# Kernel optimization log

Measured on AMD Instinct MI355X. Metric: run time of the kernel, lower is better.

## Reference

```python
"""Hybrid diffusion / flow-matching backbone: DEPTH post-norm (DeepNorm) layers over an un-noised
context prefix plus a flattened latent grid, with adaLN shift/scale/gate conditioning.

Even layers: one combined input projection feeding two parallel head groups,
  A = centred short gated convolution (4 channel groups, 256 ch) and
  B = bidirectional RWKV-7 time mixing (12 heads x 64),
  concatenated into one output projection.
Odd layers: one combined input projection feeding
  C = differential attention with 2-D axial rotary on latent tokens (6 heads, q/k 2x64, v 128) and
  D = chunked spatial-gating MLP (4 groups x 64 ch, 128-position chunks),
  concatenated into one output projection.
Every layer: expert-choice routed SwiGLU mixture (16 experts, capacity 2n/16 per routed set).

Inputs:  x (BATCH, SEQ, D_MODEL), c (BATCH, D_MODEL), ctx (BATCH, CTX_LEN, D_MODEL), c_ctx (D_MODEL,), parameters.
Output:  latent stream (BATCH, SEQ, D_MODEL).
"""
import math
import jax, jax.numpy as jnp
from jax import lax

D_MODEL = 1024
BATCH = 4
SEQ = 8192
DEPTH = 4

GRID_W = 64
CTX_LEN = 256
N_EVEN = (DEPTH + 1) // 2
N_ODD = DEPTH // 2

D_CONV = 256
CONV_WIDTH = 3
RWKV_HEADS = 12
RWKV_HD = 64
D_RWKV = RWKV_HEADS * RWKV_HD
LORA_DECAY = 64
LORA_A = 64
LORA_G = 128
RWKV_COLS = 3 * D_RWKV + 2 * LORA_DECAY + 2 * LORA_A + LORA_G
D_IN_EVEN = 3 * D_CONV + RWKV_COLS
DECAY_SCALE = math.exp(-0.5)
GN_EPS = 64e-5
DIFF_HEADS = 6
DIFF_HD = 64
DIFF_VD = 2 * DIFF_HD
D_DIFF = DIFF_HEADS * DIFF_VD
AXIS_DIM = DIFF_HD // 2
ROPE_BASE = 10000.0
Q_BLOCK = 128
GMLP_GROUPS = 4
D_GMLP = 256
GMLP_GD = D_GMLP // GMLP_GROUPS
GMLP_CHUNK = 128
D_IN_ODD = 3 * D_DIFF + 2 * D_GMLP
N_EXPERTS = 16
EC_FACTOR = 2
D_EXPERT = 2048
ALPHA = (2.0 * DEPTH) ** 0.25
BETA = (8.0 * DEPTH) ** -0.25
LN_EPS = 1e-5
RMS_EPS = 1e-5


def layer_norm(x, g, b, eps=LN_EPS):
    xf = x.astype(jnp.float32)
    mu = jnp.mean(xf, axis=-1, keepdims=True)
    var = jnp.mean(jnp.square(xf - mu), axis=-1, keepdims=True)
    return ((xf - mu) * lax.rsqrt(var + eps)).astype(x.dtype) * g + b


def rms_norm(x, g):
    xf = x.astype(jnp.float32)
    return (xf * lax.rsqrt(jnp.mean(jnp.square(xf), axis=-1, keepdims=True) + RMS_EPS)).astype(x.dtype) * g


def shift_prev(u):
    return jnp.pad(u, ((0, 0), (1, 0), (0, 0)))[:, :-1]


def shift_next(u):
    return jnp.pad(u, ((0, 0), (0, 1), (0, 0)))[:, 1:]


def short_conv_mixer(p, conv_w):
    """p (B,T,3*D_CONV) -> (B,T,D_CONV): Bg * conv3(Cg * xin), centred depthwise width-3 conv."""
    bg, cg, xin = jnp.split(p, 3, axis=-1)
    u = cg * xin
    return bg * (conv_w[0] * shift_prev(u) + conv_w[1] * u + conv_w[2] * shift_next(u))


def rwkv_features(p, shift_mu, decay_up, decay_0, a_up, a_0, g_up, k_xi, k_alpha):
    """p (B,T,RWKV_COLS) -> r,kk,v (B,T,H,K); w,a,k_rep (B,T,2,H,K) per direction; g (B,T,D_RWKV)."""
    B, T, _ = p.shape
    H, K = RWKV_HEADS, RWKV_HD
    p = p + shift_mu * (0.5 * (shift_prev(p) + shift_next(p)) - p)
    r, k, v, dd, da, dg = jnp.split(
        p, [D_RWKV, 2 * D_RWKV, 3 * D_RWKV, 3 * D_RWKV + 2 * LORA_DECAY,
            3 * D_RWKV + 2 * LORA_DECAY + 2 * LORA_A], axis=-1)
    dd = dd.reshape(B, T, 2, LORA_DECAY)
    da = da.reshape(B, T, 2, LORA_A)
    w = jnp.exp(-DECAY_SCALE * jax.nn.sigmoid(decay_0 + jnp.einsum("btdr,drc->btdc", jnp.tanh(dd), decay_up)))
    a = jax.nn.sigmoid(a_0 + jnp.einsum("btdr,drc->btdc", da, a_up))
    g = jax.nn.sigmoid(dg) @ g_up
    kk = (k * k_xi).reshape(B, T, H, K)
    kk = kk * lax.rsqrt(jnp.sum(jnp.square(kk.astype(jnp.float32)), axis=-1, keepdims=True) + 1e-12).astype(kk.dtype)
    w = w.reshape(B, T, 2, H, K)
    a = a.reshape(B, T, 2, H, K)
    k_rep = k.reshape(B, T, 1, H, K) * (1.0 + (a - 1.0) * k_alpha.reshape(H, K))
    return (r.reshape(B, T, H, K), w, kk, a, k_rep, v.reshape(B, T, H, K), g)


def wkv_scan(s0, feats, d, reverse):
    """Generalised delta-rule scan of direction d. s0 (B,H,V,K) float32 -> (final state, y (B,T,H,V))."""
    r, w, kk, a, k_rep, v, _ = feats

    def step(s, inp):
        r_t, w_t, kk_t, a_t, k_t, v_t = inp
        sa = jnp.einsum("bhvk,bhk->bhv", s, kk_t)
        s = (s * w_t[:, :, None, :] - sa[..., None] * (kk_t * a_t)[:, :, None, :]
             + v_t[..., None] * k_t[:, :, None, :])
        return s, jnp.einsum("bhvk,bhk->bhv", s, r_t)

    xs = tuple(jnp.swapaxes(z, 0, 1).astype(jnp.float32)
               for z in (r, w[:, :, d], kk, a[:, :, d], k_rep[:, :, d], v))
    s_final, ys = lax.scan(step, s0, xs, reverse=reverse)
    return s_final, jnp.swapaxes(ys, 0, 1)


def rwkv_output(y, feats, r_bonus, gn_g, gn_b):
    r, _, _, _, k_rep, v, g = feats
    B, T = r.shape[:2]
    H, K = RWKV_HEADS, RWKV_HD
    yn = layer_norm(y.astype(r.dtype), gn_g.reshape(H, K), gn_b.reshape(H, K), eps=GN_EPS)
    bonus = jnp.sum(r * jnp.mean(k_rep, axis=2) * r_bonus.reshape(H, K), axis=-1, keepdims=True) * v
    return g * (yn + bonus).reshape(B, T, D_RWKV)


def rwkv_mixer(pc, px, shift_mu, decay_up, decay_0, a_up, a_0, g_up, k_xi, k_alpha,
               r_bonus, gn_g, gn_b, ctx_out):
    fc = rwkv_features(pc, shift_mu, decay_up, decay_0, a_up, a_0, g_up, k_xi, k_alpha)
    fx = rwkv_features(px, shift_mu, decay_up, decay_0, a_up, a_0, g_up, k_xi, k_alpha)
    B = px.shape[0]
    y_c, y_x = [], []
    for d, rev in ((0, False), (1, True)):
        s0 = jnp.zeros((B, RWKV_HEADS, RWKV_HD, RWKV_HD), jnp.float32)
        s_ctx, yc_d = wkv_scan(s0, fc, d, rev)
        _, yx_d = wkv_scan(s_ctx, fx, d, rev)
        y_c.append(yc_d)
        y_x.append(yx_d)
    out_x = rwkv_output(y_x[0] + y_x[1], fx, r_bonus, gn_g, gn_b)
    out_c = rwkv_output(y_c[0] + y_c[1], fc, r_bonus, gn_g, gn_b) if ctx_out else None
    return out_c, out_x


def even_mixer(hc, hx, w_in, w_out, conv_w, shift_mu, decay_up, decay_0, a_up, a_0, g_up,
               k_xi, k_alpha, r_bonus, gn_g, gn_b, ctx_out):
    px = hx @ w_in
    pc = hc @ (w_in if ctx_out else w_in[:, 3 * D_CONV:])
    rw_c_in = pc[..., 3 * D_CONV:] if ctx_out else pc
    rw_c, rw_x = rwkv_mixer(rw_c_in, px[..., 3 * D_CONV:], shift_mu, decay_up, decay_0, a_up, a_0,
                            g_up, k_xi, k_alpha, r_bonus, gn_g, gn_b, ctx_out)
    yx = jnp.concatenate([short_conv_mixer(px[..., :3 * D_CONV], conv_w), rw_x], axis=-1) @ w_out
    yc = None
    if ctx_out:
        yc = jnp.concatenate([short_conv_mixer(pc[..., :3 * D_CONV], conv_w), rw_c], axis=-1) @ w_out
    return yc, yx


def axial_rope_tables(T):
    rows = T // GRID_W
    row = jnp.repeat(jnp.arange(rows), GRID_W).astype(jnp.float32)
    col = jnp.tile(jnp.arange(GRID_W), rows).astype(jnp.float32)
    inv = ROPE_BASE ** (-jnp.arange(0, AXIS_DIM, 2, dtype=jnp.float32) / AXIS_DIM)
    ang_r = row[:, None] * inv
    ang_c = col[:, None] * inv
    return jnp.cos(ang_r), jnp.sin(ang_r), jnp.cos(ang_c), jnp.sin(ang_c)


def rotate(x, cos, sin):
    x1, x2 = jnp.split(x, 2, axis=-1)
    cos = cos[None, :, None, None, :].astype(x.dtype)
    sin = sin[None, :, None, None, :].astype(x.dtype)
    return jnp.concatenate([x1 * cos - x2 * sin, x1 * sin + x2 * cos], axis=-1)


def axial_rope(x, tables):
    cr, sr, cc, sc = tables
    return jnp.concatenate([rotate(x[..., :AXIS_DIM], cr, sr), rotate(x[..., AXIS_DIM:], cc, sc)], axis=-1)


def diff_attn(q, k, v, lam):
    """q (B,H,2,Q,dh), k (B,H,2,L,dh), v (B,H,L,2dh) -> (B,H,Q,2dh)."""
    s = jnp.einsum("bhmqd,bhmkd->bhmqk", q, k).astype(jnp.float32) * (DIFF_HD ** -0.5)
    p = jax.nn.softmax(s, axis=-1)
    pd = (p[:, :, 0] - lam * p[:, :, 1]).astype(v.dtype)
    return jnp.einsum("bhqk,bhkv->bhqv", pd, v)


def diff_attention_mixer(qc, kc, vc, qx, kx, vx, lam_q1, lam_k1, lam_q2, lam_k2, subln_g, lam_init):
    B, T, _ = qx.shape
    tables = axial_rope_tables(T)

    def split_qk(z):
        return z.reshape(B, z.shape[1], DIFF_HEADS, 2, DIFF_HD)

    def to_bhm(z):
        return jnp.transpose(z, (0, 2, 3, 1, 4))

    def v_heads(z):
        return jnp.transpose(z.reshape(B, z.shape[1], DIFF_HEADS, DIFF_VD), (0, 2, 1, 3))

    def head_norm(o):
        return (rms_norm(o, subln_g) * (1.0 - lam_init)).reshape(B, o.shape[1], D_DIFF)

    lam = (jnp.exp(jnp.sum(lam_q1 * lam_k1).astype(jnp.float32))
           - jnp.exp(jnp.sum(lam_q2 * lam_k2).astype(jnp.float32)) + lam_init)
    kc_h, vc_h = to_bhm(split_qk(kc)), v_heads(vc)
    qx_h = to_bhm(axial_rope(split_qk(qx), tables))
    k_all = jnp.concatenate([kc_h, to_bhm(axial_rope(split_qk(kx), tables))], axis=3)
    v_all = jnp.concatenate([vc_h, v_heads(vx)], axis=2)
    nb = T // Q_BLOCK
    q_blocks = jnp.moveaxis(qx_h.reshape(B, DIFF_HEADS, 2, nb, Q_BLOCK, DIFF_HD), 3, 0)
    o_blocks = lax.map(lambda qb: diff_attn(qb, k_all, v_all, lam), q_blocks)
    out_x = head_norm(jnp.transpose(o_blocks, (1, 0, 3, 2, 4)).reshape(B, T, DIFF_HEADS, DIFF_VD))
    out_c = None
    if qc is not None:
        o_c = diff_attn(to_bhm(split_qk(qc)), kc_h, vc_h, lam)
        out_c = head_norm(jnp.transpose(o_c, (0, 2, 1, 3)))
    return out_c, out_x


def chunk_gmlp(p, ln_g, ln_b, ws, bs):
    """p (B,T,2*D_GMLP) -> (B,T,D_GMLP): u * (W_s v + b) within 128-position chunks, per channel group."""
    B, T, _ = p.shape
    u, v = jnp.split(jax.nn.gelu(p, approximate=False), 2, axis=-1)
    v = layer_norm(v, ln_g, ln_b).reshape(B, T // GMLP_CHUNK, GMLP_CHUNK, GMLP_GROUPS, GMLP_GD)
    mixed = jnp.einsum("gpq,bnqgc->bnpgc", ws, v) + jnp.transpose(bs)[None, None, :, :, None]
    return u * mixed.reshape(B, T, D_GMLP)


def odd_mixer(hc, hx, w_in, w_out, lam_q1, lam_k1, lam_q2, lam_k2, subln_g,
              gmlp_ln_g, gmlp_ln_b, gmlp_ws, gmlp_bs, lam_init, ctx_out):
    px = hx @ w_in
    qx, kx, vx, gx = jnp.split(px, [D_DIFF, 2 * D_DIFF, 3 * D_DIFF], axis=-1)
    if ctx_out:
        qc, kc, vc, gc = jnp.split(hc @ w_in, [D_DIFF, 2 * D_DIFF, 3 * D_DIFF], axis=-1)
    else:
        kc, vc = jnp.split(hc @ w_in[:, D_DIFF:3 * D_DIFF], 2, axis=-1)
        qc, gc = None, None
    att_c, att_x = diff_attention_mixer(qc, kc, vc, qx, kx, vx, lam_q1, lam_k1, lam_q2, lam_k2,
                                        subln_g, lam_init)
    yx = jnp.concatenate([att_x, chunk_gmlp(gx, gmlp_ln_g, gmlp_ln_b, gmlp_ws, gmlp_bs)], axis=-1) @ w_out
    yc = None
    if ctx_out:
        yc = jnp.concatenate([att_c, chunk_gmlp(gc, gmlp_ln_g, gmlp_ln_b, gmlp_ws, gmlp_bs)], axis=-1) @ w_out
    return yc, yx


def expert_choice_ffn(h, w_router, w_e1, w_e3, w_e2):
    """h (B,T,D): each sample's set of T tokens is routed on its own; expert e picks top-C tokens."""
    B, T, _ = h.shape
    cap = EC_FACTOR * T // N_EXPERTS
    aff = jax.nn.softmax(jnp.einsum("btd,de->bte", h, w_router).astype(jnp.float32), axis=-1)
    gate, idx = lax.top_k(jnp.swapaxes(aff, 1, 2), cap)
    b_idx = jnp.arange(B)[:, None, None]
    xs = h[b_idx, idx]
    hid = jax.nn.silu(jnp.einsum("becd,edf->becf", xs, w_e1)) * jnp.einsum("becd,edf->becf", xs, w_e3)
    ye = jnp.einsum("becf,efd->becd", hid, w_e2) * gate[..., None].astype(h.dtype)
    return jnp.zeros_like(h).at[b_idx, idx].add(ye)


def setup_inputs(seed: int = 0) -> dict:
    key = jax.random.key(seed)
    D = D_MODEL
    specs = [
        ("x", (BATCH, SEQ, D), "n", 0.0, 1.0),
        ("c", (BATCH, D), "n", 0.0, 1.0),
        ("ctx", (BATCH, CTX_LEN, D), "n", 0.0, 1.0),
        ("c_ctx", (D,), "n", 0.0, 1.0),
        ("w_mod", (DEPTH, D, 6 * D), "n", 0.0, 0.5 * D ** -0.5),
        ("b_mod", (DEPTH, 6 * D), "n", 0.0, 0.02),
        ("ln_g", (DEPTH, 2, D), "n", 1.0, 0.02),
        ("ln_b", (DEPTH, 2, D), "n", 0.0, 0.02),
        ("even_w_in", (N_EVEN, D, D_IN_EVEN), "n", 0.0, D ** -0.5),
        ("even_w_out", (N_EVEN, D_CONV + D_RWKV, D), "n", 0.0, BETA * (D_CONV + D_RWKV) ** -0.5),
        ("conv_w", (N_EVEN, CONV_WIDTH, D_CONV), "n", 0.0, CONV_WIDTH ** -0.5),
        ("shift_mu", (N_EVEN, RWKV_COLS), "u", 0.0, 1.0),
        ("decay_up", (N_EVEN, 2, LORA_DECAY, D_RWKV), "n", 0.0, 0.1 * LORA_DECAY ** -0.5),
        ("decay_0", (N_EVEN, 2, D_RWKV), "n", 0.0, 1.0),
        ("a_up", (N_EVEN, 2, LORA_A, D_RWKV), "n", 0.0, 0.5 * LORA_A ** -0.5),
        ("a_0", (N_EVEN, 2, D_RWKV), "n", 0.0, 1.0),
        ("g_up", (N_EVEN, LORA_G, D_RWKV), "n", 0.0, LORA_G ** -0.5),
        ("k_xi", (N_EVEN, D_RWKV), "n", 0.85, 0.05),
        ("k_alpha", (N_EVEN, D_RWKV), "n", 1.0, 0.05),
        ("r_bonus", (N_EVEN, D_RWKV), "n", 0.0, 0.1),
        ("gn_g", (N_EVEN, D_RWKV), "n", 1.0, 0.02),
        ("gn_b", (N_EVEN, D_RWKV), "n", 0.0, 0.02),
        ("odd_w_in", (N_ODD, D, D_IN_ODD), "n", 0.0, D ** -0.5),
        ("odd_w_out", (N_ODD, D_DIFF + D_GMLP, D), "n", 0.0, BETA * (D_DIFF + D_GMLP) ** -0.5),
        ("lam_q1", (N_ODD, DIFF_HD), "n", 0.0, 0.1),
        ("lam_k1", (N_ODD, DIFF_HD), "n", 0.0, 0.1),
        ("lam_q2", (N_ODD, DIFF_HD), "n", 0.0, 0.1),
        ("lam_k2", (N_ODD, DIFF_HD), "n", 0.0, 0.1),
        ("subln_g", (N_ODD, DIFF_VD), "n", 1.0, 0.02),
        ("gmlp_ln_g", (N_ODD, D_GMLP), "n", 1.0, 0.02),
        ("gmlp_ln_b", (N_ODD, D_GMLP), "n", 0.0, 0.02),
        ("gmlp_ws", (N_ODD, GMLP_GROUPS, GMLP_CHUNK, GMLP_CHUNK), "n", 0.0, 0.5 * GMLP_CHUNK ** -0.5),
        ("gmlp_bs", (N_ODD, GMLP_GROUPS, GMLP_CHUNK), "n", 1.0, 0.1),
        ("w_router", (DEPTH, D, N_EXPERTS), "n", 0.0, D ** -0.5),
        ("w_e1", (DEPTH, N_EXPERTS, D, D_EXPERT), "n", 0.0, D ** -0.5),
        ("w_e3", (DEPTH, N_EXPERTS, D, D_EXPERT), "n", 0.0, D ** -0.5),
        ("w_e2", (DEPTH, N_EXPERTS, D_EXPERT, D), "n", 0.0, BETA * D_EXPERT ** -0.5),
    ]
    keys = jax.random.split(key, len(specs))
    out = {}
    for i, (name, shape, kind, centre, scale) in enumerate(specs):
        if kind == "u":
            sample = jax.random.uniform(keys[i], shape, jnp.float32)
        else:
            sample = jax.random.normal(keys[i], shape, jnp.float32)
        out[name] = centre + scale * sample
    return out


def reference(x, c, ctx, c_ctx, w_mod, b_mod, ln_g, ln_b, even_w_in, even_w_out, conv_w, shift_mu,
              decay_up, decay_0, a_up, a_0, g_up, k_xi, k_alpha, r_bonus, gn_g, gn_b,
              odd_w_in, odd_w_out, lam_q1, lam_k1, lam_q2, lam_k2, subln_g, gmlp_ln_g, gmlp_ln_b,
              gmlp_ws, gmlp_bs, w_router, w_e1, w_e3, w_e2):
    for l in range(DEPTH):
        ctx_out = l < DEPTH - 1
        i = l // 2
        mod_x = jax.nn.silu(c) @ w_mod[l] + b_mod[l]
        mod_c = jax.nn.silu(c_ctx) @ w_mod[l] + b_mod[l]
        sh_m, sc_m, g_m, sh_f, sc_f, g_f = jnp.split(mod_x[:, None, :], 6, axis=-1)
        csh_m, csc_m, cg_m, csh_f, csc_f, cg_f = jnp.split(mod_c, 6)
        hx = x * (1.0 + sc_m) + sh_m
        hc = ctx * (1.0 + csc_m) + csh_m
        if l % 2 == 0:
            yc, yx = even_mixer(hc, hx, even_w_in[i], even_w_out[i], conv_w[i], shift_mu[i],
                                decay_up[i], decay_0[i], a_up[i], a_0[i], g_up[i], k_xi[i],
                                k_alpha[i], r_bonus[i], gn_g[i], gn_b[i], ctx_out)
        else:
            lam_init = 0.8 - 0.6 * math.exp(-0.3 * l)
            yc, yx = odd_mixer(hc, hx, odd_w_in[i], odd_w_out[i], lam_q1[i], lam_k1[i], lam_q2[i],
                               lam_k2[i], subln_g[i], gmlp_ln_g[i], gmlp_ln_b[i], gmlp_ws[i],
                               gmlp_bs[i], lam_init, ctx_out)
        x = layer_norm(ALPHA * x + g_m * yx, ln_g[l, 0], ln_b[l, 0])
        x = layer_norm(ALPHA * x + g_f * expert_choice_ffn(x * (1.0 + sc_f) + sh_f, w_router[l],
                                                           w_e1[l], w_e3[l], w_e2[l]),
                       ln_g[l, 1], ln_b[l, 1])
        if ctx_out:
            ctx = layer_norm(ALPHA * ctx + cg_m * yc, ln_g[l, 0], ln_b[l, 0])
            ctx = layer_norm(ALPHA * ctx + cg_f * expert_choice_ffn(ctx * (1.0 + csc_f) + csh_f, w_router[l],
                                                                    w_e1[l], w_e3[l], w_e2[l]),
                             ln_g[l, 1], ln_b[l, 1])
    return x
```

## Files before the change

kernel.hip:

```cpp
#include <hip/hip_runtime.h>
#include <cstdio>
#include <cstdint>
#include <cmath>

#ifndef MK_MULTI
#define MK_MULTI 0
#endif
#ifndef CHUNKED_SCAN
#define CHUNKED_SCAN 1
#endif

#define GAS __attribute__((address_space(1)))
#define LAS __attribute__((address_space(3)))
typedef unsigned short bf16_t;
typedef short bf16x8 __attribute__((ext_vector_type(8)));
typedef float f32x4 __attribute__((ext_vector_type(4)));
typedef float f32x2 __attribute__((ext_vector_type(2)));
typedef float f32x16 __attribute__((ext_vector_type(16)));
typedef unsigned u32x4 __attribute__((ext_vector_type(4)));
typedef unsigned u32x2 __attribute__((ext_vector_type(2)));
typedef __bf16 bf16x2_t __attribute__((ext_vector_type(2)));

constexpr int NB = 4, TT = 8192, DM = 1024, NLAT = NB * TT, CTXL = 256, NCTX = NB * CTXL, MROWS = NLAT + NCTX;
constexpr int DEPTH = 4;
constexpr int D_CONV = 256, RW_H = 12, RW_K = 64, D_RWKV = 768, RWKV_COLS = 2688, D_IN_EVEN = 3456, D_IN_EVEN_PAD = 3584;
constexpr int D_DIFF = 768, D_GMLP = 256, D_IN_ODD = 2816;
constexpr int NEXP = 16, D_EXP = 2048, CAP_L = 1024, CAP_C = 32, ESLOTS = 4352;
constexpr int P_LD = 3584;
constexpr int LORA_K = 384, LORA_N = 3840;
constexpr int LKEYS = CTXL + TT;
constexpr float ALPHA_DN = 1.6817928305074290f;
constexpr float DECAY_SCALE = 0.6065306597126334f;
constexpr float GN_EPS = 64e-5f, LN_EPS = 1e-5f, RMS_EPS = 1e-5f;
constexpr float QSCALE = 0.125f * 1.4426950408889634f;

constexpr size_t al256(size_t x) { return (x + 255) & ~(size_t)255; }
constexpr size_t WS_CTL = 0;
constexpr size_t CTL_BYTES = 65536;
constexpr size_t WS_MOD = WS_CTL + CTL_BYTES;
constexpr size_t WS_ROPE = WS_MOD + al256((size_t)DEPTH * 5 * 6144 * 4);
constexpr size_t WS_WIN = WS_ROPE + 32768;
constexpr size_t WS_WOUT = WS_WIN + (size_t)D_IN_EVEN_PAD * DM * 2;
constexpr size_t WS_WLORA = WS_WOUT + (size_t)DM * DM * 2;
constexpr size_t WS_WE13 = WS_WLORA + (size_t)LORA_N * LORA_K * 2;
constexpr size_t WE13_BYTES = (size_t)NEXP * 4096 * DM * 2, WE2_BYTES = (size_t)NEXP * DM * D_EXP * 2;
constexpr size_t WS_WE2 = WS_WE13 + 2 * WE13_BYTES;
constexpr size_t WS_X = WS_WE2 + 2 * WE2_BYTES;
constexpr size_t WS_H = WS_X + (size_t)MROWS * DM * 4;
constexpr size_t WS_A2 = WS_H + (size_t)MROWS * DM * 2;
constexpr size_t WS_P = WS_A2 + (size_t)MROWS * DM * 2;
constexpr size_t WS_AFF = WS_P + (size_t)MROWS * P_LD * 2;
constexpr size_t WS_SLOT = WS_AFF + (size_t)MROWS * 16 * 4;
constexpr size_t WS_IDX = WS_SLOT + (size_t)MROWS * 16 * 4;
constexpr size_t WS_GATE = WS_IDX + al256((size_t)NEXP * ESLOTS * 4);
constexpr size_t WS_R2 = WS_GATE + al256((size_t)NEXP * ESLOTS * 4);
constexpr int SC_REC = 1408, SC_ROW = 12 * SC_REC, SC_W = 0, SC_R = 512, SC_KK = 640, SC_V = 768, SC_B = 896, SC_KR = 1024;
constexpr size_t WS_SCN = WS_R2;
constexpr size_t WS_G = WS_SCN + (size_t)MROWS * SC_ROW;
constexpr size_t WS_LIN = WS_G + (size_t)MROWS * 768 * 2;
constexpr int CS_L = 64, CS_NCH = LKEYS / CS_L, CS_UNITS = NB * RW_H * 2;
constexpr size_t WS_CHK = WS_LIN + (size_t)MROWS * 384 * 2;
constexpr size_t WS_EVEN_END = WS_CHK + (size_t)CS_UNITS * CS_NCH * 32768;
constexpr size_t WS_Y = WS_P;
constexpr size_t WS_Q = WS_R2;
constexpr size_t WS_KA = WS_Q + (size_t)MROWS * 768 * 2;
constexpr size_t WS_VT = WS_KA + (size_t)NB * LKEYS * 768 * 2;
constexpr size_t WS_HID = WS_R2;
constexpr size_t WS_YE = WS_HID + (size_t)NEXP * ESLOTS * D_EXP * 2;
constexpr size_t WS_END = WS_EVEN_END;
static_assert(WS_END <= (size_t)2147483648ull, "workspace over 2 GiB");
static_assert((size_t)2 * MROWS * 768 * 4 <= (size_t)MROWS * P_LD * 2, "Y aliases P");
static_assert(WS_YE + (size_t)NEXP * ESLOTS * DM * 2 <= WS_END, "moe region");

constexpr int LDS_BYTES = 147456;
constexpr int LDS_MISC = 140 * 1024;
constexpr int LDS_PTAB = LDS_MISC + 256;
constexpr int NWAVES = 8, NTHR = 512;

__device__ __forceinline__ unsigned f2bf(float f) { unsigned u = __float_as_uint(f); return (u + 0x7fffu + ((u >> 16) & 1u)) >> 16; }
__device__ __forceinline__ unsigned pk2(float lo, float hi) { f32x2 v = {lo, hi}; bf16x2_t b = __builtin_convertvector(v, bf16x2_t); return __builtin_bit_cast(unsigned, b); }
__device__ __forceinline__ float bflo(unsigned u) { return __uint_as_float(u << 16); }
__device__ __forceinline__ float bfhi(unsigned u) { return __uint_as_float(u & 0xffff0000u); }
__device__ __forceinline__ float bf2f(bf16_t b) { return __uint_as_float((unsigned)b << 16); }
__device__ __forceinline__ float sigmoidf_(float x) { return 1.f / (1.f + __expf(-x)); }
__device__ __forceinline__ float wave_sum(float v) {
#pragma unroll
    for (int o = 1; o < 64; o <<= 1) v += __shfl_xor(v, o);
    return v;
}
__device__ __forceinline__ float sum16(float v) {
#pragma unroll
    for (int o = 1; o < 16; o <<= 1) v += __shfl_xor(v, o);
    return v;
}
__device__ __forceinline__ f32x4 ld4bf_(const void* p) { const u32x2 u = *(const u32x2*)p; return (f32x4){bflo(u.x), bfhi(u.x), bflo(u.y), bfhi(u.y)}; }
__device__ __forceinline__ void st4bf_(void* p, f32x4 v) { u32x2 o; o.x = pk2(v[0], v[1]); o.y = pk2(v[2], v[3]); *(u32x2*)p = o; }
__device__ __forceinline__ float max3f(float a, float b, float c) { float r; asm("v_max3_f32 %0, %1, %2, %3" : "=v"(r) : "v"(a), "v"(b), "v"(c)); return r; }
__device__ __forceinline__ int crow(int r, int hi) { return (r & 3) + 8 * (r >> 2) + 4 * hi; }
__device__ __forceinline__ float gelu_erf(float x) { return 0.5f * x * (1.f + erff(x * 0.70710678118654752f)); }

#define XB_TMO      128
#define XB_XCNT(j)  (256  + 64 * (j))
#define XB_XSUB(j)  (1280 + 64 * (j))
#define XB_XGEN(j)  (2304 + 64 * (j))
#define XB_TOP      3328
#define XB_TOPGEN   3392
#define XCD_BAR_WORDS 3456
#define XB_SPIN_CAP (1u << 20)

__device__ __forceinline__ unsigned xb_ld(unsigned* p)              { return __hip_atomic_load(p, __ATOMIC_RELAXED, __HIP_MEMORY_SCOPE_AGENT); }
__device__ __forceinline__ unsigned xb_add(unsigned* p, unsigned v) { return __hip_atomic_fetch_add(p, v, __ATOMIC_RELAXED, __HIP_MEMORY_SCOPE_AGENT); }
__device__ __forceinline__ unsigned xb_xcc_id() { return (unsigned)__builtin_amdgcn_s_getreg((3 << 11) | 20) & 0xFu; }
#define XB_SPIN(cond, bar) do { unsigned _sp = 0; while (cond) { __builtin_amdgcn_s_sleep(1); \
    if ((++_sp & 255u) == 0u) { if (xb_ld(&(bar)[XB_TMO])) break; if (_sp > XB_SPIN_CAP) { atomicAdd(&(bar)[XB_TMO], 1u); break; } } } } while (0)

struct XcdBarrier { unsigned* bar; unsigned x; volatile LAS unsigned* st; };

__device__ __forceinline__ XcdBarrier xcd_barrier_post(unsigned* bar, volatile LAS unsigned* st) {
    XcdBarrier b; b.bar = bar; b.x = xb_xcc_id(); b.st = st;
    if (threadIdx.x == 0) (void)xb_add(&bar[XB_XCNT(b.x)], 1u);
    return b;
}
__device__ __forceinline__ void xcd_barrier_complete(unsigned* bar, unsigned x, unsigned& nloc, unsigned& nx) {
    const unsigned G = gridDim.x * gridDim.y * gridDim.z;
    unsigned sum, cnt, mine, sp = 0u;
    for (;;) {
        sum = 0u; cnt = 0u; mine = 0u;
#pragma unroll
        for (unsigned j = 0; j < 16; ++j) { const unsigned c = xb_ld(&bar[XB_XCNT(j)]); sum += c; cnt += (c > 0u) ? 1u : 0u; mine = (j == x) ? c : mine; }
        if (sum == G) break;
        __builtin_amdgcn_s_sleep(1);
        if ((++sp & 255u) == 0u) { if (xb_ld(&bar[XB_TMO])) break; if (sp > XB_SPIN_CAP) { atomicAdd(&bar[XB_TMO], 1u); break; } }
    }
    nloc = mine > 0u ? mine : 1u; nx = cnt > 0u ? cnt : 1u;
}
__device__ __forceinline__ void xcd_barrier(const XcdBarrier& b) {
    asm volatile("s_waitcnt vmcnt(0)" ::: "memory");
    __syncthreads();
    if (threadIdx.x == 0) {
        unsigned* bar = b.bar;
        __builtin_amdgcn_s_waitcnt(0);
        unsigned nloc = b.st[0], nx = b.st[1];
        if (nloc == 0u) { xcd_barrier_complete(bar, b.x, nloc, nx); b.st[0] = nloc; b.st[1] = nx; }
        const unsigned old = xb_add(&bar[XB_XSUB(b.x)], 1u);
        const unsigned gen = old / nloc;
        if (old + 1u == (gen + 1u) * nloc) {
            __builtin_amdgcn_fence(__ATOMIC_RELEASE, "agent");
            asm volatile("s_waitcnt vmcnt(0)" ::: "memory");
            const unsigned og = xb_add(&bar[XB_TOP], 1u);
            const unsigned tg = og / nx;
            if (og + 1u == (tg + 1u) * nx) xb_add(&bar[XB_TOPGEN], 1u);
            else XB_SPIN(xb_ld(&bar[XB_TOPGEN]) == tg, bar);
            __builtin_amdgcn_fence(__ATOMIC_ACQUIRE, "agent");
            xb_add(&bar[XB_XGEN(b.x)], 1u);
            asm volatile("s_waitcnt vmcnt(0)" ::: "memory");
        } else {
            XB_SPIN(xb_ld(&bar[XB_XGEN(b.x)]) == gen, bar);
            __builtin_amdgcn_fence(__ATOMIC_ACQUIRE, "agent");
            asm volatile("s_waitcnt vmcnt(0)" ::: "memory");
        }
    }
    __syncthreads();
}

namespace pg8 {
constexpr int BM = 256, BK = 64, HALF = 128, HTB = HALF * BK * 2, STAGE_BYTES = 8 * HTB, NXCD = 8, WGM = 8;
__host__ __device__ __forceinline__ int lds_byte(int r, int c) { const int st = (r >> 4) * 2 + (c >> 5), rr = r & 15, cc = c & 31, ob = rr * 64 + cc * 2; return st * 1024 + (ob ^ (((ob >> 9) & 1) << 5)); }
__host__ __device__ __forceinline__ void stage_rc(int b, int& R, int& C) { const int st = b / 1024, sb = b % 1024, swz = sb ^ (((sb >> 9) & 1) << 5); R = (st >> 1) * 16 + swz / 64; C = (st & 1) * 32 + (swz % 64) / 2; }

struct Unit { int pm, pn; };
struct Gemm { const bf16_t* A; const bf16_t* Bt; int K; };

template <int MODE> struct Order {
    int nM, nN, nwg, G, c; const int* idx; long bstride;
    __device__ __forceinline__ void init(int nM_, int nN_, int G_, int c_, const int* idx_, long bstride_) { nM = nM_; nN = nN_; nwg = nM * nN; G = G_; c = c_; idx = idx_; bstride = bstride_; }
    __device__ __forceinline__ bool next(int i, Unit& u) const {
        const long L = (long)i * G + c; if (L >= nwg) return false;
        int wgid = (int)L; { const int q = nwg / NXCD, r = nwg % NXCD, xcd = wgid % NXCD, off = wgid / NXCD; wgid = (xcd < r ? xcd * (q + 1) : r * (q + 1) + (xcd - r) * q) + off; }
        const int nig = WGM * nN, gid = wgid / nig, fm = gid * WGM, gsz = (nM - fm) < WGM ? (nM - fm) : WGM;
        u.pm = fm + ((wgid % nig) % gsz); u.pn = (wgid % nig) / gsz; return true;
    }
    __device__ __forceinline__ unsigned arow(const Unit& u, int r) const { if (MODE == 1) return (unsigned)idx[u.pm * BM + r]; return (unsigned)(u.pm * BM + r); }
    __device__ __forceinline__ long bbase(const Unit& u, int K) const { long o = (long)u.pn * BM * K; if (MODE != 0) o += (long)(u.pm / 17) * bstride; return o; }
};

template <class Epi, class Sched>
__device__ __forceinline__ void gemm_phase(LAS unsigned char* lds, const Gemm g, const Sched& S, const Epi& E) {
    int tid = threadIdx.x; asm volatile("" : "+v"(tid));
    const int wid = __builtin_amdgcn_readfirstlane(tid >> 6), wr = wid >> 2, wc = wid & 3;
    const int K = g.K, nt = K / BK;
    unsigned voffB[2];
    { const int lane = tid & 63, fr = lane & 15, fq = lane >> 4; (void)fr; (void)fq; }
#pragma unroll
    for (int i = 0; i < 2; ++i) { int R, Cc; stage_rc(tid * 16 + i * 8192, R, Cc); voffB[i] = (unsigned)(R * K + Cc) * 2u; }
    const size_t kstep = (size_t)(BK * 2);
    const size_t hstep = (size_t)HALF * K * 2;
    const unsigned ldsw = (unsigned)wid * 1024u;
    const int aoff = lds_byte(wr * 64 + (tid & 15), ((tid & 63) >> 4) * 8), boff = lds_byte(wc * 32 + (tid & 15), ((tid & 63) >> 4) * 8);
#define PG8_SA(b, h) (((b) * 2 + (h)) * HTB)
#define PG8_SB(b, h) ((4 + (b) * 2 + (h)) * HTB)
#define PG8_STAGE(bufoff, gbase, voff) do { _Pragma("unroll") for (int _i = 0; _i < 2; ++_i) \
        __builtin_amdgcn_global_load_lds((const unsigned*)((const char*)(gbase) + (voff)[_i]), (LAS unsigned*)(lds + (bufoff) + ldsw + _i * 8192), 16, 0, 0); } while (0)
#define PG8_LDA(dst, b, h) do { _Pragma("unroll") for (int m = 0; m < 4; ++m) _Pragma("unroll") for (int k = 0; k < 2; ++k) dst[m][k] = *(const LAS bf16x8*)(lds + PG8_SA(b, h) + aoff + m * 2048 + k * 1024); } while (0)
#define PG8_LDB(dst, b, h) do { _Pragma("unroll") for (int n = 0; n < 2; ++n) _Pragma("unroll") for (int k = 0; k < 2; ++k) dst[n][k] = *(const LAS bf16x8*)(lds + PG8_SB(b, h) + boff + n * 2048 + k * 1024); } while (0)
#define PG8_MMA(ai, bj, At, Bt) do { __builtin_amdgcn_s_setprio(1); _Pragma("unroll") for (int m = 0; m < 4; ++m) _Pragma("unroll") for (int n = 0; n < 2; ++n) _Pragma("unroll") for (int k = 0; k < 2; ++k) \
        acc[ai][bj][m][n] = __builtin_amdgcn_mfma_f32_16x16x32_bf16(Bt[n][k], At[m][k], acc[ai][bj][m][n], 0, 0, 0); __builtin_amdgcn_s_setprio(0); } while (0)
#define PG8_WAIT_V(n) asm volatile("s_waitcnt vmcnt(" #n ")" ::: "memory")
#define PG8_WAIT_L(n) asm volatile("s_waitcnt lgkmcnt(" #n ")" ::: "memory")
#define PG8_BAR __builtin_amdgcn_s_barrier()
#define PG8_SCHED __builtin_amdgcn_sched_barrier(0)
#define PG8_ROWOFFS(dst, u, tq) do { _Pragma("unroll") for (int _i = 0; _i < 2; ++_i) { int _R, _C; stage_rc((tq) * 16 + _i * 8192, _R, _C); _Pragma("unroll") for (int _h = 0; _h < 2; ++_h) dst[_h][_i] = (S.arow(u, _h * HALF + _R) * (unsigned)K + (unsigned)_C) * 2u; } } while (0)
    Unit cur, nxt; int ui = 0;
    if (!S.next(0, cur)) return;
    f32x4 acc[2][2][4][2];
#pragma unroll
    for (int a = 0; a < 2; ++a)
#pragma unroll
        for (int b = 0; b < 2; ++b)
#pragma unroll
            for (int m = 0; m < 4; ++m)
#pragma unroll
                for (int n = 0; n < 2; ++n) acc[a][b][m][n] = (f32x4){0.f, 0.f, 0.f, 0.f};
    bf16x8 At[4][2], B0[2][2], B1[2][2];
    unsigned vcur[2][2];
    PG8_ROWOFFS(vcur, cur, tid);
    const char* const Ab = (const char*)g.A;
    const char* cB = (const char*)g.Bt + (size_t)S.bbase(cur, K) * 2;
    PG8_STAGE(PG8_SB(0, 0), cB, voffB); PG8_STAGE(PG8_SB(0, 1), cB + hstep, voffB); PG8_STAGE(PG8_SA(0, 0), Ab, vcur[0]); PG8_STAGE(PG8_SA(0, 1), Ab, vcur[1]);
    if (wr == 1) PG8_BAR;
    PG8_WAIT_V(2); PG8_BAR;
    PG8_STAGE(PG8_SB(1, 0), cB + kstep, voffB); PG8_STAGE(PG8_SA(1, 0), Ab + kstep, vcur[0]); PG8_STAGE(PG8_SB(1, 1), cB + hstep + kstep, voffB);
    PG8_WAIT_V(6); PG8_BAR;
    for (;;) {
        const bool has_next = S.next(ui + 1, nxt);
        const char* nB = has_next ? (const char*)g.Bt + (size_t)S.bbase(nxt, K) * 2 : cB;
        for (int t = 0; t < nt; t += 2) {
            const bool last = (t == nt - 2);
            const char* a1 = Ab + (size_t)(t + 1) * kstep;
            const char* a2 = last ? Ab : Ab + (size_t)(t + 2) * kstep; const char* b2 = last ? nB : cB + (size_t)(t + 2) * kstep;
            const char* a3 = a2 + kstep; const char* b3 = b2 + kstep;
            PG8_LDB(B0, 0, 0); PG8_LDB(B1, 0, 1); PG8_SCHED; PG8_LDA(At, 0, 0); PG8_STAGE(PG8_SA(1, 1), a1, vcur[1]);
            PG8_WAIT_V(8); PG8_WAIT_L(0); PG8_BAR; PG8_MMA(0, 0, At, B0); PG8_MMA(0, 1, At, B1); PG8_BAR; PG8_SCHED;
            if (last && has_next) { int tq = tid; asm volatile("" : "+v"(tq)); PG8_ROWOFFS(vcur, nxt, tq); }
            PG8_LDA(At, 0, 1); PG8_STAGE(PG8_SB(0, 0), b2, voffB); PG8_STAGE(PG8_SB(0, 1), b2 + hstep, voffB); PG8_STAGE(PG8_SA(0, 0), a2, vcur[0]);
            PG8_WAIT_V(8); PG8_WAIT_L(0); PG8_BAR; PG8_MMA(1, 0, At, B0); PG8_MMA(1, 1, At, B1); PG8_BAR; PG8_SCHED;
            PG8_LDB(B0, 1, 0); PG8_LDB(B1, 1, 1); PG8_SCHED; PG8_LDA(At, 1, 0); PG8_STAGE(PG8_SA(0, 1), a2, vcur[1]);
            PG8_WAIT_V(8); PG8_WAIT_L(0); PG8_BAR; PG8_MMA(0, 0, At, B0); PG8_MMA(0, 1, At, B1); PG8_BAR; PG8_SCHED;
            PG8_LDA(At, 1, 1); PG8_STAGE(PG8_SB(1, 0), b3, voffB); PG8_STAGE(PG8_SB(1, 1), b3 + hstep, voffB); PG8_STAGE(PG8_SA(1, 0), a3, vcur[0]);
            PG8_WAIT_V(8); PG8_WAIT_L(0); PG8_BAR; PG8_MMA(1, 0, At, B0); PG8_MMA(1, 1, At, B1); PG8_BAR; PG8_SCHED;
        }
        if (wr == 0) PG8_BAR;
        { int tz = tid; asm volatile("" : "+v"(tz)); const int ln = tz & 63; E(acc, cur, wr, wc, ln & 15, ln >> 4); }
        if (!has_next) break;
#pragma unroll
        for (int a = 0; a < 2; ++a)
#pragma unroll
            for (int b = 0; b < 2; ++b)
#pragma unroll
                for (int m = 0; m < 4; ++m)
#pragma unroll
                    for (int n = 0; n < 2; ++n) acc[a][b][m][n] = (f32x4){0.f, 0.f, 0.f, 0.f};
        cur = nxt; cB = nB; ++ui;
        if (wr == 1) PG8_BAR;
    }
    PG8_WAIT_V(0);
    PG8_BAR;
#undef PG8_SA
#undef PG8_SB
#undef PG8_STAGE
#undef PG8_LDA
#undef PG8_LDB
#undef PG8_MMA
#undef PG8_WAIT_V
#undef PG8_WAIT_L
#undef PG8_BAR
#undef PG8_SCHED
#undef PG8_ROWOFFS
}

#define EPI_LOOP for (int ai = 0; ai < 2; ++ai) for (int m = 0; m < 4; ++m) for (int bj = 0; bj < 2; ++bj) for (int n = 0; n < 2; ++n)
struct EpiBf16 {
    bf16_t* O; int ldc;
    __device__ __forceinline__ void operator()(const f32x4 (&acc)[2][2][4][2], const Unit& u, int wr, int wc, int fr, int fq) const {
        const int row0 = u.pm * BM + wr * 64 + fr, col0 = u.pn * BM + wc * 32 + 4 * fq;
#pragma unroll
        for (int ai = 0; ai < 2; ++ai)
#pragma unroll
            for (int m = 0; m < 4; ++m) { bf16_t* rowp = O + (size_t)(row0 + ai * HALF + m * 16) * ldc + col0;
#pragma unroll
                for (int bj = 0; bj < 2; ++bj)
#pragma unroll
                    for (int n = 0; n < 2; ++n) { const f32x4 v = acc[ai][bj][m][n]; u32x2 o; o.x = pk2(v[0], v[1]); o.y = pk2(v[2], v[3]); *(u32x2*)(rowp + bj * HALF + n * 16) = o; } }
    }
};
struct EpiOdd {
    bf16_t* P; bf16_t* Q; bf16_t* KA; const float* rope;
    __device__ __forceinline__ void operator()(const f32x4 (&acc)[2][2][4][2], const Unit& u, int wr, int wc, int fr, int fq) const {
        const int row0 = u.pm * BM + wr * 64 + fr, col0 = u.pn * BM + wc * 32 + 4 * fq;
        if (u.pn >= 6) {
#pragma unroll
            for (int ai = 0; ai < 2; ++ai)
#pragma unroll
                for (int m = 0; m < 4; ++m) { bf16_t* rowp = P + (size_t)(row0 + ai * HALF + m * 16) * P_LD + col0;
#pragma unroll
                    for (int bj = 0; bj < 2; ++bj)
#pragma unroll
                        for (int n = 0; n < 2; ++n) { const f32x4 v = acc[ai][bj][m][n]; u32x2 o; o.x = pk2(v[0], v[1]); o.y = pk2(v[2], v[3]); *(u32x2*)(rowp + bj * HALF + n * 16) = o; } }
            return;
        }
        const bool isk = u.pn >= 3, isctx = u.pm >= NLAT / BM; const int axis = wc & 1;
        const int cq = col0 - (isk ? 768 : 0);
#pragma unroll
        for (int ai = 0; ai < 2; ++ai)
#pragma unroll
            for (int m = 0; m < 4; ++m) { const int row = row0 + ai * HALF + m * 16;
                f32x4 cs = {1.f, 1.f, 1.f, 1.f}, sn = {0.f, 0.f, 0.f, 0.f}; size_t orow;
                if (!isctx) { const int t = row & (TT - 1); const int pos = axis ? 128 + (t & 63) : (t >> 6);
                    cs = *(const f32x4*)(rope + pos * 16 + 4 * fq); sn = *(const f32x4*)(rope + 192 * 16 + pos * 16 + 4 * fq);
                    orow = isk ? (size_t)(row >> 13) * LKEYS + CTXL + t : (size_t)row; }
                else { const int rc = row - NLAT; orow = isk ? (size_t)(rc >> 8) * LKEYS + (rc & 255) : (size_t)row; }
                bf16_t* op = (isk ? KA : Q) + orow * 768 + cq; const float sc = isk ? 1.f : QSCALE;
#pragma unroll
                for (int bj = 0; bj < 2; ++bj) { const f32x4 x1 = acc[ai][bj][m][0], x2 = acc[ai][bj][m][1];
                    const f32x4 o1 = (x1 * cs - x2 * sn) * sc, o2 = (x1 * sn + x2 * cs) * sc;
                    u32x2 a; a.x = pk2(o1[0], o1[1]); a.y = pk2(o1[2], o1[3]); *(u32x2*)(op + bj * HALF) = a;
                    u32x2 b; b.x = pk2(o2[0], o2[1]); b.y = pk2(o2[2], o2[3]); *(u32x2*)(op + bj * HALF + 16) = b; } }
    }
};
struct EpiRes {
    float* X; const float* modl;
    __device__ __forceinline__ void operator()(const f32x4 (&acc)[2][2][4][2], const Unit& u, int wr, int wc, int fr, int fq) const {
        const int row0 = u.pm * BM + wr * 64 + fr, col0 = u.pn * BM + wc * 32 + 4 * fq;
        const int mi = (u.pm * BM < NLAT) ? (u.pm * BM) / TT : 4;
        const float* gate = modl + mi * 6144 + 2 * DM;
        f32x4 gv[2][2];
#pragma unroll
        for (int bj = 0; bj < 2; ++bj)
#pragma unroll
            for (int n = 0; n < 2; ++n) gv[bj][n] = *(const f32x4*)(gate + col0 + bj * HALF + n * 16);
#pragma unroll
        for (int ai = 0; ai < 2; ++ai)
#pragma unroll
            for (int m = 0; m < 4; ++m) { float* rowp = X + (size_t)(row0 + ai * HALF + m * 16) * DM + col0;
#pragma unroll
                for (int bj = 0; bj < 2; ++bj)
#pragma unroll
                    for (int n = 0; n < 2; ++n) { f32x4* p = (f32x4*)(rowp + bj * HALF + n * 16); const f32x4 x = *p; *p = x * ALPHA_DN + gv[bj][n] * acc[ai][bj][m][n]; } }
    }
};
struct EpiSwiGLU {
    bf16_t* HID;
    __device__ __forceinline__ void operator()(const f32x4 (&acc)[2][2][4][2], const Unit& u, int wr, int wc, int fr, int fq) const {
        const int row0 = u.pm * BM + wr * 64 + fr, f0 = u.pn * HALF + wc * 32 + 4 * fq;
#pragma unroll
        for (int ai = 0; ai < 2; ++ai)
#pragma unroll
            for (int m = 0; m < 4; ++m) { bf16_t* rowp = HID + (size_t)(row0 + ai * HALF + m * 16) * D_EXP + f0;
#pragma unroll
                for (int n = 0; n < 2; ++n) { const f32x4 a = acc[ai][0][m][n], b = acc[ai][1][m][n]; float h[4];
#pragma unroll
                    for (int j = 0; j < 4; ++j) h[j] = a[j] / (1.f + __expf(-a[j])) * b[j];
                    u32x2 o; o.x = pk2(h[0], h[1]); o.y = pk2(h[2], h[3]); *(u32x2*)(rowp + n * 16) = o; } }
    }
};
struct EpiYE {
    bf16_t* YE; const float* gate;
    __device__ __forceinline__ void operator()(const f32x4 (&acc)[2][2][4][2], const Unit& u, int wr, int wc, int fr, int fq) const {
        const int row0 = u.pm * BM + wr * 64 + fr, col0 = u.pn * BM + wc * 32 + 4 * fq;
#pragma unroll
        for (int ai = 0; ai < 2; ++ai)
#pragma unroll
            for (int m = 0; m < 4; ++m) { const int row = row0 + ai * HALF + m * 16; const float gt = gate[row]; bf16_t* rowp = YE + (size_t)row * DM + col0;
#pragma unroll
                for (int bj = 0; bj < 2; ++bj)
#pragma unroll
                    for (int n = 0; n < 2; ++n) { const f32x4 v = acc[ai][bj][m][n] * gt; u32x2 o; o.x = pk2(v[0], v[1]); o.y = pk2(v[2], v[3]); *(u32x2*)(rowp + bj * HALF + n * 16) = o; } }
    }
};
struct EpiLora {
    unsigned char* SCN; bf16_t* G; const float* decay0; const float* a0; const float* kalpha;
    __device__ __forceinline__ void operator()(const f32x4 (&acc)[2][2][4][2], const Unit& u, int wr, int wc, int fr, int fq) const {
        const int row0 = u.pm * BM + wr * 64 + fr;
        const int seg = u.pn / 3, cb = (u.pn % 3) * BM + wc * 32 + 4 * fq;
#pragma unroll
        for (int bj = 0; bj < 2; ++bj)
#pragma unroll
            for (int n = 0; n < 2; ++n) {
                const int col = cb + bj * HALF + n * 16, head = col >> 6, kx = col & 63;
                if (seg < 2) {
                    const f32x4 d0 = *(const f32x4*)(decay0 + seg * 768 + col);
#pragma unroll
                    for (int ai = 0; ai < 2; ++ai)
#pragma unroll
                        for (int m = 0; m < 4; ++m) { const int row = row0 + ai * HALF + m * 16; f32x4 w;
#pragma unroll
                            for (int j = 0; j < 4; ++j) { const float lw = -DECAY_SCALE * sigmoidf_(d0[j] + acc[ai][bj][m][n][j]); w[j] = CHUNKED_SCAN ? lw : __expf(lw); }
                            *(f32x4*)(SCN + (size_t)(row * 12 + head) * SC_REC + SC_W + seg * 256 + kx * 4) = w; }
                } else if (seg < 4) {
                    const int d = seg - 2;
                    const f32x4 a00 = *(const f32x4*)(a0 + d * 768 + col), kal = *(const f32x4*)(kalpha + col);
#pragma unroll
                    for (int ai = 0; ai < 2; ++ai)
#pragma unroll
                        for (int m = 0; m < 4; ++m) { const int row = row0 + ai * HALF + m * 16; unsigned char* base = SCN + (size_t)(row * 12 + head) * SC_REC + kx * 2;
                            const f32x4 kk = ld4bf_(base + SC_KK); const f32x4 ks = ld4bf_(base + SC_KR + 256 * d); f32x4 bb, kr;
#pragma unroll
                            for (int j = 0; j < 4; ++j) { const float a = sigmoidf_(a00[j] + acc[ai][bj][m][n][j]); bb[j] = kk[j] * a; kr[j] = ks[j] * (1.f + (a - 1.f) * kal[j]); }
                            st4bf_(base + SC_B + 256 * d, bb); st4bf_(base + SC_KR + 256 * d, kr); }
                } else {
#pragma unroll
                    for (int ai = 0; ai < 2; ++ai)
#pragma unroll
                        for (int m = 0; m < 4; ++m) { const int row = row0 + ai * HALF + m * 16; const f32x4 v = acc[ai][bj][m][n]; u32x2 o; o.x = pk2(v[0], v[1]); o.y = pk2(v[2], v[3]);
                            *(u32x2*)(G + (size_t)row * 768 + col) = o; }
                }
            }
    }
};
}

struct Args { const float* in[37]; float* out; unsigned char* ws; int lo, hi; };
enum { I_X = 0, I_C, I_CTX, I_CCTX, I_WMOD, I_BMOD, I_LNG, I_LNB, I_EWIN, I_EWOUT, I_CONVW, I_MU, I_DUP, I_D0, I_AUP, I_A0, I_GUP, I_KXI, I_KAL, I_RBON, I_GNG, I_GNB,
       I_OWIN, I_OWOUT, I_LQ1, I_LK1, I_LQ2, I_LK2, I_SUBG, I_GLNG, I_GLNB, I_GWS, I_GBS, I_WR, I_WE1, I_WE3, I_WE2 };

struct Ctx {
    LAS unsigned char* lds;
    int tid, lane, wave, G, vcu, gw, NGW;
};
__device__ __forceinline__ void mkctx(Ctx& C, LAS unsigned char* lds) {
    int tid = threadIdx.x; asm volatile("" : "+v"(tid));
    C.lds = lds; C.tid = tid; C.lane = tid & 63; C.wave = __builtin_amdgcn_readfirstlane(tid >> 6);
    C.G = gridDim.x; { const int bx = blockIdx.x; C.vcu = (C.G % 8 == 0) ? (bx % 8) * (C.G / 8) + bx / 8 : bx; }
    C.gw = blockIdx.x * NWAVES + C.wave; C.NGW = C.G * NWAVES;
}
__device__ __forceinline__ void ldargs(Args& A, LAS unsigned char* lds) {
    LAS const u32x2* tb = (LAS const u32x2*)(lds + LDS_PTAB); asm volatile("" : "+v"(tb));
#pragma unroll
    for (int i = 0; i < 37; ++i) { const u32x2 v = tb[i]; A.in[i] = (const float*)(((unsigned long long)(unsigned)__builtin_amdgcn_readfirstlane((int)v.y) << 32) | (unsigned)__builtin_amdgcn_readfirstlane((int)v.x)); }
    { const u32x2 v = tb[37]; A.out = (float*)(((unsigned long long)(unsigned)__builtin_amdgcn_readfirstlane((int)v.y) << 32) | (unsigned)__builtin_amdgcn_readfirstlane((int)v.x)); }
    { const u32x2 v = tb[38]; A.ws = (unsigned char*)(((unsigned long long)(unsigned)__builtin_amdgcn_readfirstlane((int)v.y) << 32) | (unsigned)__builtin_amdgcn_readfirstlane((int)v.x)); }
    A.lo = 0; A.hi = 0;
}
__device__ __forceinline__ int row_mi(int row) { return row < NLAT ? (row >> 13) : 4; }

__device__ __forceinline__ void phase_init(const Ctx& C, const Args& A) {
    unsigned char* ws = A.ws;
    float* MOD = (float*)(ws + WS_MOD);
    LAS float* sv = (LAS float*)C.lds;
    LAS float* red = sv + 5 * 1024;
    for (int i = C.tid; i < 5 * 1024; i += NTHR) { const int v = i >> 10, k = i & 1023; const float c = (v < 4) ? A.in[I_C][v * DM + k] : A.in[I_CCTX][k]; sv[i] = c / (1.f + __expf(-c)); }
    __syncthreads();
    const int j = C.tid & 127, kp = C.tid >> 7;
    for (int it = blockIdx.x; it < DEPTH * 48; it += C.G) {
        const int l = it / 48, cg = it % 48, col = cg * 128 + j;
        const float* W = A.in[I_WMOD] + (size_t)l * DM * 6144 + col;
        float a0 = 0.f, a1 = 0.f, a2 = 0.f, a3 = 0.f, a4 = 0.f;
#pragma unroll 4
        for (int k = kp * 256; k < kp * 256 + 256; ++k) { const float w = W[(size_t)k * 6144]; a0 += sv[k] * w; a1 += sv[1024 + k] * w; a2 += sv[2048 + k] * w; a3 += sv[3072 + k] * w; a4 += sv[4096 + k] * w; }
        red[(kp * 5 + 0) * 128 + j] = a0; red[(kp * 5 + 1) * 128 + j] = a1; red[(kp * 5 + 2) * 128 + j] = a2; red[(kp * 5 + 3) * 128 + j] = a3; red[(kp * 5 + 4) * 128 + j] = a4;
        __syncthreads();
        for (int o = C.tid; o < 5 * 128; o += NTHR) { const int v = o >> 7, jj = o & 127; const int cc = cg * 128 + jj;
            const float s = red[(0 * 5 + v) * 128 + jj] + red[(1 * 5 + v) * 128 + jj] + red[(2 * 5 + v) * 128 + jj] + red[(3 * 5 + v) * 128 + jj];
            MOD[((size_t)l * 5 + v) * 6144 + cc] = s + A.in[I_BMOD][l * 6144 + cc]; }
        __syncthreads();
    }
    if (blockIdx.x == C.G - 1) { float* rope = (float*)(ws + WS_ROPE);
        for (int i = C.tid; i < 192 * 16; i += NTHR) { const int pos = i >> 4, j = i & 15; const float ang = (float)(pos < 128 ? pos : pos - 128) * powf(10000.f, -(float)j * (1.f / 16.f));
            rope[i] = cosf(ang); rope[192 * 16 + i] = sinf(ang); } }
    f32x4* X4 = (f32x4*)(ws + WS_X);
    const f32x4* x4 = (const f32x4*)A.in[I_X]; const f32x4* c4 = (const f32x4*)A.in[I_CTX];
    const size_t nl = (size_t)NLAT * DM / 4, nc = (size_t)NCTX * DM / 4;
    for (size_t i = (size_t)blockIdx.x * NTHR + C.tid; i < nl + nc; i += (size_t)C.G * NTHR) X4[i] = (i < nl) ? x4[i] : c4[i - nl];
}

__device__ __forceinline__ void transpose_item(const float* W, int ldw, int k0, int n0, bf16_t* WT, int ldt, int drow0, LAS float* scr, int lane) {
    { float v[64]; const float* src = W + (size_t)k0 * ldw + n0 + lane;
#pragma unroll
      for (int k = 0; k < 64; ++k) v[k] = __builtin_nontemporal_load(src + (size_t)k * ldw);
#pragma unroll
      for (int k = 0; k < 64; ++k) scr[k * 65 + lane] = v[k]; }
    asm volatile("s_waitcnt lgkmcnt(0)" ::: "memory");
    const int c = lane & 7;
#pragma unroll
    for (int j = 0; j < 8; ++j) { const int n = (lane >> 3) + 8 * j; const LAS float* s = scr + (8 * c) * 65 + n;
        u32x4 o; o.x = pk2(s[0 * 65], s[1 * 65]); o.y = pk2(s[2 * 65], s[3 * 65]); o.z = pk2(s[4 * 65], s[5 * 65]); o.w = pk2(s[6 * 65], s[7 * 65]);
        *(u32x4*)(WT + (size_t)(drow0 + n) * ldt + k0 + 8 * c) = o; }
    asm volatile("s_waitcnt lgkmcnt(0)" ::: "memory");
}
__device__ __forceinline__ void conv_items(const Ctx& C, const Args& A, int l, int gw, int NGW, bool do_in, bool do_out, bool do_exp) {
    unsigned char* ws = A.ws;
    const int i2 = l >> 1; const bool odd = (l & 1);
    LAS float* scr = (LAS float*)C.lds + C.wave * (64 * 65);
    bf16_t* WIN = (bf16_t*)(ws + WS_WIN); bf16_t* WOUT = (bf16_t*)(ws + WS_WOUT); bf16_t* WE13 = (bf16_t*)(ws + WS_WE13 + (size_t)(l & 1) * WE13_BYTES); bf16_t* WE2 = (bf16_t*)(ws + WS_WE2 + (size_t)(l & 1) * WE2_BYTES);
    const int nin = odd ? D_IN_ODD : D_IN_EVEN;
    const float* win = odd ? A.in[I_OWIN] + (size_t)i2 * DM * D_IN_ODD : A.in[I_EWIN] + (size_t)i2 * DM * D_IN_EVEN;
    const float* wout = odd ? A.in[I_OWOUT] + (size_t)i2 * DM * DM : A.in[I_EWOUT] + (size_t)i2 * DM * DM;
    const int n_in = do_in ? 16 * (nin / 64) : 0, n_out = do_out ? 16 * 16 : 0, n_e13 = do_exp ? NEXP * 2 * 16 * 32 : 0, n_e2 = do_exp ? NEXP * 32 * 16 : 0;
    const int total = n_in + n_out + n_e13 + n_e2;
    for (int it = gw; it < total; it += NGW) {
        int r = it;
        if (r < n_in) { const int nb = nin / 64, kb = r / nb, nn = r % nb; transpose_item(win, nin, kb * 64, nn * 64, WIN, DM, nn * 64, scr, C.lane); continue; } r -= n_in;
        if (r < n_out) { const int kb = r / 16, nn = r % 16; transpose_item(wout, DM, kb * 64, nn * 64, WOUT, DM, nn * 64, scr, C.lane); continue; } r -= n_out;
        if (r < n_e13) { const int e = r / 1024, q = r % 1024, mat = q / 512, q2 = q % 512, kb = q2 / 32, nn = q2 % 32;
            const float* W = (mat ? A.in[I_WE3] : A.in[I_WE1]) + ((size_t)l * NEXP + e) * DM * D_EXP;
            const int f0 = nn * 64; const int drow = (f0 >> 7) * 256 + mat * 128 + (f0 & 127);
            transpose_item(W, D_EXP, kb * 64, f0, WE13 + (size_t)e * 4096 * DM, DM, drow, scr, C.lane); continue; } r -= n_e13;
        { const int e = r / 512, q = r % 512, kb = q / 16, nn = q % 16;
            const float* W = A.in[I_WE2] + ((size_t)l * NEXP + e) * D_EXP * DM;
            transpose_item(W, DM, kb * 64, nn * 64, WE2 + (size_t)e * DM * D_EXP, D_EXP, nn * 64, scr, C.lane); }
    }
}
__device__ __forceinline__ void phase_conv(const Ctx& C, const Args& A, int l) {
    unsigned char* ws = A.ws;
    const int i2 = l >> 1; const bool odd = (l & 1);
    bf16_t* WIN = (bf16_t*)(ws + WS_WIN);
    const bool early = CHUNKED_SCAN && odd;
    conv_items(C, A, l, C.gw, C.NGW, !early, true, !early);
    if (!odd) {
        u32x4* z = (u32x4*)(WIN + (size_t)D_IN_EVEN * DM);
        for (int i = blockIdx.x * NTHR + C.tid; i < (D_IN_EVEN_PAD - D_IN_EVEN) * DM / 8; i += C.G * NTHR) z[i] = (u32x4){0u, 0u, 0u, 0u};
        bf16_t* WL = (bf16_t*)(ws + WS_WLORA);
        const float* dup = A.in[I_DUP] + (size_t)i2 * 2 * 64 * 768; const float* aup = A.in[I_AUP] + (size_t)i2 * 2 * 64 * 768; const float* gup = A.in[I_GUP] + (size_t)i2 * 128 * 768;
        for (int i = blockIdx.x * NTHR + C.tid; i < LORA_N * LORA_K; i += C.G * NTHR) {
            const int kk = i / LORA_N, n = i % LORA_N, seg = n / 768, col = n % 768; float v = 0.f;
            if (seg == 0) { if (kk < 64) v = dup[(size_t)(0 * 64 + kk) * 768 + col]; }
            else if (seg == 1) { if (kk >= 64 && kk < 128) v = dup[(size_t)(1 * 64 + kk - 64) * 768 + col]; }
            else if (seg == 2) { if (kk >= 128 && kk < 192) v = aup[(size_t)(0 * 64 + kk - 128) * 768 + col]; }
            else if (seg == 3) { if (kk >= 192 && kk < 256) v = aup[(size_t)(1 * 64 + kk - 192) * 768 + col]; }
            else { if (kk >= 256) v = gup[(size_t)(kk - 256) * 768 + col]; }
            WL[(size_t)n * LORA_K + kk] = (bf16_t)f2bf(v);
        }
    }
}

__device__ __forceinline__ void phase_modh(const Ctx& C, const Args& A, int l) {
    const float* X = (const float*)(A.ws + WS_X); bf16_t* H = (bf16_t*)(A.ws + WS_H); const float* MOD = (const float*)(A.ws + WS_MOD) + (size_t)l * 5 * 6144;
    for (int row = C.gw; row < MROWS; row += C.NGW) {
        const float* md = MOD + row_mi(row) * 6144;
#pragma unroll
        for (int j = 0; j < 4; ++j) { const int col = 4 * C.lane + 256 * j; const f32x4 x = *(const f32x4*)(X + (size_t)row * DM + col), sh = *(const f32x4*)(md + col), sc = *(const f32x4*)(md + DM + col);
            const f32x4 h = x * (sc + 1.f) + sh; u32x2 o; o.x = pk2(h[0], h[1]); o.y = pk2(h[2], h[3]); *(u32x2*)(H + (size_t)row * DM + col) = o; }
    }
}

__device__ __forceinline__ f32x4 ld4bf(const bf16_t* p) { const u32x2 u = *(const u32x2*)p; return (f32x4){bflo(u.x), bfhi(u.x), bflo(u.y), bfhi(u.y)}; }
__device__ __forceinline__ void st4bf(bf16_t* p, f32x4 v) { u32x2 o; o.x = pk2(v[0], v[1]); o.y = pk2(v[2], v[3]); *(u32x2*)p = o; }
__device__ __forceinline__ void seq_info(int row, bool& hasp, bool& hasn) {
    if (row < NLAT) { const int t = row & (TT - 1); hasp = t > 0; hasn = t < TT - 1; }
    else { const int t = (row - NLAT) & (CTXL - 1); hasp = t > 0; hasn = t < CTXL - 1; }
}
__device__ __forceinline__ void phase_ef1(const Ctx& C, const Args& A, int l) {
    const int i2 = l >> 1; unsigned char* ws = A.ws;
    const bf16_t* P = (const bf16_t*)(ws + WS_P); bf16_t* A2 = (bf16_t*)(ws + WS_A2); unsigned char* SCN = ws + WS_SCN; bf16_t* LIN = (bf16_t*)(ws + WS_LIN);
    const float* cw = A.in[I_CONVW] + (size_t)i2 * 3 * 256; const float* mu = A.in[I_MU] + (size_t)i2 * RWKV_COLS; const float* kxi = A.in[I_KXI] + (size_t)i2 * 768;
    const f32x4 z4 = {0.f, 0.f, 0.f, 0.f};
    for (int row = C.gw; row < MROWS; row += C.NGW) {
        bool hasp, hasn; seq_info(row, hasp, hasn);
        const bf16_t* p0 = P + (size_t)row * P_LD; const bf16_t* pm = p0 - P_LD; const bf16_t* pp = p0 + P_LD;
        {
            const int j4 = 4 * C.lane;
            const f32x4 bg = ld4bf(p0 + j4), u0 = ld4bf(p0 + 256 + j4) * ld4bf(p0 + 512 + j4);
            const f32x4 um = hasp ? ld4bf(pm + 256 + j4) * ld4bf(pm + 512 + j4) : z4, up = hasn ? ld4bf(pp + 256 + j4) * ld4bf(pp + 512 + j4) : z4;
            const f32x4 w0 = *(const f32x4*)(cw + j4), w1 = *(const f32x4*)(cw + 256 + j4), w2 = *(const f32x4*)(cw + 512 + j4);
            st4bf(A2 + (size_t)row * DM + j4, bg * (w0 * um + w1 * u0 + w2 * up));
        }
#pragma unroll
        for (int it = 0; it < 11; ++it) {
            const int c = it * 256 + 4 * C.lane;
            if (c < RWKV_COLS) {
                const f32x4 x0 = ld4bf(p0 + 768 + c), xm = hasp ? ld4bf(pm + 768 + c) : z4, xp = hasn ? ld4bf(pp + 768 + c) : z4, m4 = *(const f32x4*)(mu + c);
                const f32x4 ps = x0 + m4 * ((xm + xp) * 0.5f - x0);
                if (it < 3) { const int head = c >> 6, kx = c & 63; st4bf_(SCN + (size_t)(row * 12 + head) * SC_REC + SC_R + kx * 2, ps); }
                else if (it < 6) { const int c1 = c - 768, head = c1 >> 6, kx = c1 & 63; const f32x4 kv = ps * *(const f32x4*)(kxi + c1);
                    const float ss = sum16(kv[0] * kv[0] + kv[1] * kv[1] + kv[2] * kv[2] + kv[3] * kv[3]); const float rn = rsqrtf(ss + 1e-12f);
                    unsigned char* base = SCN + (size_t)(row * 12 + head) * SC_REC + kx * 2;
                    st4bf_(base + SC_KK, kv * rn); st4bf_(base + SC_KR, ps); st4bf_(base + SC_KR + 256, ps); }
                else if (it < 9) { const int c1 = c - 1536, head = c1 >> 6, kx = c1 & 63; st4bf_(SCN + (size_t)(row * 12 + head) * SC_REC + SC_V + kx * 2, ps); }
                else { const int c1 = c - 2304; f32x4 o;
                    if (c1 < 128) { o = (f32x4){tanhf(ps[0]), tanhf(ps[1]), tanhf(ps[2]), tanhf(ps[3])}; }
                    else if (c1 < 256) { o = ps; }
                    else { o = (f32x4){sigmoidf_(ps[0]), sigmoidf_(ps[1]), sigmoidf_(ps[2]), sigmoidf_(ps[3])}; }
                    st4bf(LIN + (size_t)row * LORA_K + c1, o); }
            }
        }
    }
}

__device__ __forceinline__ int scan_row(int i, int b, int d) {
    if (d == 0) return i < CTXL ? NLAT + b * CTXL + i : b * TT + (i - CTXL);
    return i < CTXL ? NLAT + b * CTXL + (CTXL - 1 - i) : b * TT + (TT - 1 - (i - CTXL));
}
__device__ __forceinline__ float red8(float v) {
    v += __uint_as_float((unsigned)__builtin_amdgcn_update_dpp(0, (int)__float_as_uint(v), 0xB1, 0xF, 0xF, true));
    v += __uint_as_float((unsigned)__builtin_amdgcn_update_dpp(0, (int)__float_as_uint(v), 0x4E, 0xF, 0xF, true));
    v += __uint_as_float((unsigned)__builtin_amdgcn_update_dpp(0, (int)__float_as_uint(v), 0x141, 0xF, 0xF, true));
    return v;
}
__device__ __forceinline__ float red16(float v) {
    v += __uint_as_float((unsigned)__builtin_amdgcn_update_dpp(0, (int)__float_as_uint(v), 0xB1, 0xF, 0xF, true));
    v += __uint_as_float((unsigned)__builtin_amdgcn_update_dpp(0, (int)__float_as_uint(v), 0x4E, 0xF, 0xF, true));
    v += __uint_as_float((unsigned)__builtin_amdgcn_update_dpp(0, (int)__float_as_uint(v), 0x141, 0xF, 0xF, true));
    v += __uint_as_float((unsigned)__builtin_amdgcn_update_dpp(0, (int)__float_as_uint(v), 0x140, 0xF, 0xF, true));
    return v;
}
__device__ __forceinline__ void phase_scan(const Ctx& C, const Args& A) {
    for (int u = blockIdx.x; u < 192; u += C.G) {
    const int half = u & 1, d = (u >> 1) & 1, h = (u >> 2) % 12, b = u / 48;
    const unsigned char* SCN = A.ws + WS_SCN; float* Y = (float*)(A.ws + WS_Y) + (size_t)d * MROWS * 768;
    LAS float* buf = (LAS float*)C.lds; LAS float* ybuf = buf + 2 * 32 * 352;
    constexpr int NCH = LKEYS / 32;
    u32x4 st[4];
    int ps_[4], psrc[4], pdst[4]; bool pf32[4];
#pragma unroll
    for (int j = 0; j < 4; ++j) { const int p = C.tid + NTHR * j; const int s = p / 52, q = p % 52; ps_[j] = s;
        if (q < 16) { psrc[j] = SC_W + 256 * d + q * 16; pdst[j] = s * 352 + q * 4; pf32[j] = true; }
        else if (q < 48) { const int vec = (q - 16) >> 3, part = (q - 16) & 7; const int so = vec == 0 ? SC_KK : vec == 1 ? SC_B + 256 * d : vec == 2 ? SC_KR + 256 * d : SC_R;
            psrc[j] = so + part * 16; pdst[j] = s * 352 + 64 * (vec + 1) + part * 8; pf32[j] = false; }
        else { const int part = q - 48; psrc[j] = SC_V + half * 64 + part * 16; pdst[j] = s * 352 + 320 + part * 8; pf32[j] = false; } }
    const int sgn = d ? -1 : 1;
    const unsigned char* SCNh = SCN + (size_t)h * SC_REC;
#define SCAN_ROW0(c) (((c) * 32 < CTXL) ? (NLAT + b * CTXL + (d ? CTXL - 1 - (c) * 32 : (c) * 32)) : (b * TT + (d ? TT - 1 - ((c) * 32 - CTXL) : (c) * 32 - CTXL)))
#define SCAN_LOADG(c) do { const int row0_ = SCAN_ROW0(c); _Pragma("unroll") for (int j = 0; j < 4; ++j) if (j < 3 || C.tid < 1664 - 3 * NTHR) { \
        st[j] = *(const u32x4*)(SCNh + (size_t)(row0_ + sgn * ps_[j]) * SC_ROW + psrc[j]); } } while (0)
#define SCAN_STORE(bi) do { _Pragma("unroll") for (int j = 0; j < 4; ++j) if (j < 3 || C.tid < 1664 - 3 * NTHR) { LAS float* dp = buf + (bi) * (32 * 352) + pdst[j]; \
        if (pf32[j]) *(LAS u32x4*)dp = st[j]; \
        else { *(LAS f32x4*)dp = (f32x4){bflo(st[j].x), bfhi(st[j].x), bflo(st[j].y), bfhi(st[j].y)}; *(LAS f32x4*)(dp + 4) = (f32x4){bflo(st[j].z), bfhi(st[j].z), bflo(st[j].w), bfhi(st[j].w)}; } } } while (0)
    SCAN_LOADG(0); SCAN_STORE(0); __syncthreads();
    f32x2 Sa = {0.f, 0.f}, Sb = {0.f, 0.f};
    const int rl = C.lane >> 4, ks = C.lane & 15;
    float ycol = 0.f;
#define SC_LD(R, s) do { const LAS float* bp_ = cur + (s) * 352 + ks * 4; \
        R##w = *(const LAS f32x4*)(bp_); R##k = *(const LAS f32x4*)(bp_ + 64); R##b = *(const LAS f32x4*)(bp_ + 128); R##q = *(const LAS f32x4*)(bp_ + 192); R##r = *(const LAS f32x4*)(bp_ + 256); \
        R##vv = cur[(s) * 352 + 320 + C.wave * 4 + rl]; } while (0)
#define SC_LO(v) ((f32x2){v[0], v[1]})
#define SC_HI(v) ((f32x2){v[2], v[3]})
#define SC_DPP(x, ctrl) __uint_as_float((unsigned)__builtin_amdgcn_update_dpp(0, (int)__float_as_uint(x), ctrl, 0xF, 0xF, true))
#define SC_STEP(R, P, s) do { \
        f32x2 pa = __builtin_elementwise_fma(Sb, SC_HI(R##k), Sa * SC_LO(R##k)), py = __builtin_elementwise_fma(Sb, SC_HI(P##r), Sa * SC_LO(P##r)); \
        float a_ = pa.x + pa.y, y_ = py.x + py.y; \
        a_ += SC_DPP(a_, 0xB1); y_ += SC_DPP(y_, 0xB1); a_ += SC_DPP(a_, 0x4E); y_ += SC_DPP(y_, 0x4E); \
        a_ += SC_DPP(a_, 0x141); y_ += SC_DPP(y_, 0x141); a_ += SC_DPP(a_, 0x140); y_ += SC_DPP(y_, 0x140); \
        ycol = (ks == ((s) & 15)) ? y_ : ycol; \
        const f32x2 na = {-a_, -a_}, vv2 = {R##vv, R##vv}; \
        Sa = __builtin_elementwise_fma(Sa, SC_LO(R##w), __builtin_elementwise_fma(na, SC_LO(R##b), vv2 * SC_LO(R##q))); \
        Sb = __builtin_elementwise_fma(Sb, SC_HI(R##w), __builtin_elementwise_fma(na, SC_HI(R##b), vv2 * SC_HI(R##q))); } while (0)
    f32x4 Aw, Ak, Ab, Aq, Ar, Bw, Bk, Bb, Bq, Br, Cw, Ck, Cb, Cq, Cr, Dw, Dk, Db, Dq, Dr; float Avv, Bvv, Cvv, Dvv;
    Dr = (f32x4){0.f, 0.f, 0.f, 0.f};
    for (int c = 0; c < NCH; ++c) {
        if (c + 1 < NCH) SCAN_LOADG(c + 1);
        {
            const LAS float* cur = buf + (c & 1) * (32 * 352);
            LAS float* yb = ybuf + (c & 1) * 1024 + C.wave * 4 + rl + ks * 32;
            SC_LD(A, 0); SC_LD(B, 1);
#pragma unroll 1
            for (int s = 0; s < 32; s += 4) {
                SC_LD(C, s + 2); __builtin_amdgcn_sched_barrier(0); SC_STEP(A, D, s); __builtin_amdgcn_sched_barrier(0);
                SC_LD(D, s + 3); __builtin_amdgcn_sched_barrier(0); SC_STEP(B, A, s + 1); __builtin_amdgcn_sched_barrier(0);
                SC_LD(A, s + 4); __builtin_amdgcn_sched_barrier(0); SC_STEP(C, B, s + 2); __builtin_amdgcn_sched_barrier(0);
                SC_LD(B, s + 5); __builtin_amdgcn_sched_barrier(0); SC_STEP(D, C, s + 3); __builtin_amdgcn_sched_barrier(0);
                if ((s & 15) == 12) yb[(s & 16) * 32] = ycol;
            }
        }
        if (c + 1 < NCH) SCAN_STORE((c + 1) & 1);
        __syncthreads();
        { const int row0_ = SCAN_ROW0(c);
#pragma unroll
          for (int i = 0; i < 2; ++i) { const int e = C.tid + NTHR * i, s = e >> 5, r = e & 31;
            const int row = (s > 0) ? row0_ + sgn * (s - 1) : scan_row(c * 32 - 1, b, d);
            if (s > 0 || c > 0) Y[(size_t)row * 768 + h * 64 + half * 32 + r] = ybuf[(c & 1) * 1024 + e]; } }
    }
    {
        f32x2 py = __builtin_elementwise_fma(Sb, SC_HI(Dr), Sa * SC_LO(Dr)); float y_ = py.x + py.y;
        y_ += SC_DPP(y_, 0xB1); y_ += SC_DPP(y_, 0x4E); y_ += SC_DPP(y_, 0x141); y_ += SC_DPP(y_, 0x140);
        if (ks == 0) Y[(size_t)scan_row(LKEYS - 1, b, d) * 768 + h * 64 + half * 32 + C.wave * 4 + rl] = y_;
    }
    __syncthreads();
    }
#undef SCAN_LOADG
#undef SCAN_STORE
#undef SCAN_ROW0
#undef SC_LD
#undef SC_STEP
#undef SC_LO
#undef SC_HI
#undef SC_DPP
}

constexpr int CSP = 72;
constexpr int CS_MAT = 64 * CSP * 2;
constexpr int CS_WT = 0, CS_KB = CS_MAT, CS_BB = 2 * CS_MAT, CS_RT = 3 * CS_MAT, CS_BHT = 4 * CS_MAT, CS_KHT = 5 * CS_MAT, CS_VMT = 6 * CS_MAT;
constexpr int CS_M2F = 7 * CS_MAT;
constexpr int CS_M1T = CS_M2F + 16384;
constexpr int CS_N2 = CS_M1T + CS_MAT;
constexpr int CS_GT = CS_N2 + CS_MAT;
constexpr int CS_Z = CS_M2F, CS_U = CS_M2F + CS_MAT;
constexpr int CS_GL = CS_GT + 2 * CS_MAT;
static_assert(CS_GL + 256 <= LDS_MISC, "chunked-scan LDS map");
__device__ __forceinline__ void cs_mma(f32x16& acc, const LAS unsigned char* Am, const LAS unsigned char* Bm, int ti, int tj, int r32, int hi) {
    const LAS unsigned char* ap = Am + (ti * 32 + r32) * (CSP * 2) + hi * 16; const LAS unsigned char* bp = Bm + (tj * 32 + r32) * (CSP * 2) + hi * 16;
#pragma unroll
    for (int ks = 0; ks < 4; ++ks) acc = __builtin_amdgcn_mfma_f32_32x32x16_bf16(*(const LAS bf16x8*)(ap + ks * 32), *(const LAS bf16x8*)(bp + ks * 32), acc, 0, 0, 0);
}
__device__ __forceinline__ void cs_store_t(LAS unsigned char* Om, const f32x16& acc, int ti, int tj, int r32, int hi) {
    LAS unsigned char* op = Om + (tj * 32 + r32) * (CSP * 2) + (ti * 32 + 4 * hi) * 2;
#pragma unroll
    for (int g = 0; g < 4; ++g) { u32x2 o; o.x = pk2(acc[4 * g], acc[4 * g + 1]); o.y = pk2(acc[4 * g + 2], acc[4 * g + 3]); *(LAS u32x2*)(op + g * 16) = o; }
}
#define CS_BAR() asm volatile("s_waitcnt lgkmcnt(0)\n\ts_barrier" ::: "memory")
__device__ __forceinline__ void phase_csa(const Ctx& C, const Args& A) {
    const unsigned char* SCN = A.ws + WS_SCN; unsigned char* CHK = A.ws + WS_CHK;
    LAS unsigned char* L = C.lds;
    const int r32 = C.lane & 31, hi = C.lane >> 5;
    float lwv[8]; u32x4 ukk, ub, ukr, ur, uv;
#define CSA_GEOM(cu_) const int unit = (cu_) / CS_NCH, ch = (cu_) % CS_NCH; const int d = unit & 1, h = (unit >> 1) % 12, b = unit / 24; \
        const int step0 = ch * CS_L; const int sgn = d ? -1 : 1; \
        const int row0 = (step0 < CTXL) ? (NLAT + b * CTXL + (d ? CTXL - 1 - step0 : step0)) : (b * TT + (d ? TT - 1 - (step0 - CTXL) : step0 - CTXL)); \
        const unsigned char* rec0 = SCN + (size_t)row0 * SC_ROW + (size_t)h * SC_REC;
#define CSA_LOAD(cu_) do { CSA_GEOM(cu_); \
        { const int k = C.tid & 63, sg = C.tid >> 6; _Pragma("unroll") for (int j = 0; j < 8; ++j) lwv[j] = *(const float*)(rec0 + (long)sgn * (8 * sg + j) * SC_ROW + SC_W + 256 * d + k * 4); } \
        { const int t = C.tid >> 3, k0 = (C.tid & 7) * 8; const unsigned char* rp = rec0 + (long)sgn * t * SC_ROW; \
          ukk = *(const u32x4*)(rp + SC_KK + k0 * 2); ub = *(const u32x4*)(rp + SC_B + 256 * d + k0 * 2); ukr = *(const u32x4*)(rp + SC_KR + 256 * d + k0 * 2); ur = *(const u32x4*)(rp + SC_R + k0 * 2); uv = *(const u32x4*)(rp + SC_V + k0 * 2); } } while (0)
    if ((int)blockIdx.x < CS_UNITS * CS_NCH) CSA_LOAD((int)blockIdx.x);
    for (int cu = blockIdx.x; cu < CS_UNITS * CS_NCH; cu += C.G) {
        LAS float* csf = (LAS float*)(L + CS_M2F);
        LAS float* seg = (LAS float*)(L + CS_M1T);
        { const int k = C.tid & 63, sg = C.tid >> 6;
#pragma unroll
          for (int j = 1; j < 8; ++j) lwv[j] += lwv[j - 1];
          seg[sg * 64 + k] = lwv[7];
          CS_BAR();
          float off = 0.f, tot = 0.f;
#pragma unroll
          for (int s2 = 0; s2 < 8; ++s2) { const float v = seg[s2 * 64 + k]; off += (s2 < sg) ? v : 0.f; tot += v; }
#pragma unroll
          for (int j = 0; j < 8; ++j) csf[(8 * sg + j) * 64 + k] = lwv[j] + off;
          if (sg == 7) ((LAS float*)(L + CS_GL))[k] = __expf(tot); }
        CS_BAR();
        { const int t = C.tid >> 3, k0 = (C.tid & 7) * 8;
          float wt[8], kb[8], bb[8], rt[8], bh[8], kh[8];
#pragma unroll
          for (int j = 0; j < 8; ++j) { const unsigned pkk = j < 2 ? ukk.x : j < 4 ? ukk.y : j < 6 ? ukk.z : ukk.w, pb = j < 2 ? ub.x : j < 4 ? ub.y : j < 6 ? ub.z : ub.w, pkr = j < 2 ? ukr.x : j < 4 ? ukr.y : j < 6 ? ukr.z : ukr.w, pr = j < 2 ? ur.x : j < 4 ? ur.y : j < 6 ? ur.z : ur.w;
              const float kkv = (j & 1) ? bfhi(pkk) : bflo(pkk), bv = (j & 1) ? bfhi(pb) : bflo(pb), krv = (j & 1) ? bfhi(pkr) : bflo(pkr), rv = (j & 1) ? bfhi(pr) : bflo(pr);
              const float cst = csf[t * 64 + k0 + j], csp = t > 0 ? csf[(t - 1) * 64 + k0 + j] : 0.f, csl = csf[63 * 64 + k0 + j];
              const float einv = __expf(-cst), el = __expf(csl - cst);
              wt[j] = kkv * __expf(csp); kb[j] = krv * einv; bb[j] = bv * einv; rt[j] = rv * __expf(cst); bh[j] = bv * el; kh[j] = krv * el; }
          u32x4 o;
          o.x = pk2(wt[0], wt[1]); o.y = pk2(wt[2], wt[3]); o.z = pk2(wt[4], wt[5]); o.w = pk2(wt[6], wt[7]); *(LAS u32x4*)(L + CS_WT + t * (CSP * 2) + k0 * 2) = o;
          o.x = pk2(kb[0], kb[1]); o.y = pk2(kb[2], kb[3]); o.z = pk2(kb[4], kb[5]); o.w = pk2(kb[6], kb[7]); *(LAS u32x4*)(L + CS_KB + t * (CSP * 2) + k0 * 2) = o;
          o.x = pk2(bb[0], bb[1]); o.y = pk2(bb[2], bb[3]); o.z = pk2(bb[4], bb[5]); o.w = pk2(bb[6], bb[7]); *(LAS u32x4*)(L + CS_BB + t * (CSP * 2) + k0 * 2) = o;
          o.x = pk2(rt[0], rt[1]); o.y = pk2(rt[2], rt[3]); o.z = pk2(rt[4], rt[5]); o.w = pk2(rt[6], rt[7]); *(LAS u32x4*)(L + CS_RT + t * (CSP * 2) + k0 * 2) = o;
#pragma unroll
          for (int j = 0; j < 8; ++j) { *(LAS bf16_t*)(L + CS_BHT + (k0 + j) * (CSP * 2) + t * 2) = (bf16_t)f2bf(bh[j]); *(LAS bf16_t*)(L + CS_KHT + (k0 + j) * (CSP * 2) + t * 2) = (bf16_t)f2bf(kh[j]);
              const unsigned pv = j < 2 ? uv.x : j < 4 ? uv.y : j < 6 ? uv.z : uv.w; *(LAS bf16_t*)(L + CS_VMT + (k0 + j) * (CSP * 2) + t * 2) = (bf16_t)((j & 1) ? (pv >> 16) : (pv & 0xffffu)); } }
        if (cu + C.G < CS_UNITS * CS_NCH) CSA_LOAD(cu + C.G);
        CS_BAR();
        for (int job = C.wave; job < 12; job += NWAVES) { const int p = job >> 2, ti = (job >> 1) & 1, tj = job & 1;
            f32x16 acc;
#pragma unroll
            for (int i = 0; i < 16; ++i) acc[i] = 0.f;
            if (p == 0) { cs_mma(acc, L + CS_WT, L + CS_BB, ti, tj, r32, hi);
                const int i = tj * 32 + r32; LAS float* mp = (LAS float*)(L + CS_M2F) + i * 64;
#pragma unroll
                for (int reg = 0; reg < 16; ++reg) { const int t = ti * 32 + crow(reg, hi); mp[(t & 3) * 16 + (t >> 2)] = (i < t) ? acc[reg] : 0.f; } }
            else if (p == 1) { cs_mma(acc, L + CS_WT, L + CS_KB, ti, tj, r32, hi);
                const int i = tj * 32 + r32;
#pragma unroll
                for (int reg = 0; reg < 16; ++reg) { const int t = ti * 32 + crow(reg, hi); acc[reg] = (i < t) ? acc[reg] : 0.f; }
                cs_store_t(L + CS_M1T, acc, ti, tj, r32, hi); }
            else { cs_mma(acc, L + CS_BB, L + CS_RT, ti, tj, r32, hi);
                const int t = tj * 32 + r32;
#pragma unroll
                for (int reg = 0; reg < 16; ++reg) { const int i = ti * 32 + crow(reg, hi); acc[reg] = (i <= t) ? acc[reg] : 0.f; }
                cs_store_t(L + CS_N2, acc, ti, tj, r32, hi); } }
        CS_BAR();
        { const int c = C.tid >> 2, q = C.tid & 3; float acc[16];
          { const LAS unsigned char* rcol = (c < 64) ? (L + CS_WT + c * 2) : (L + CS_M1T + (c - 64) * (CSP * 2)); const int rstride = (c < 64) ? CSP * 2 : 2;
#pragma unroll
            for (int j = 0; j < 16; ++j) acc[j] = bf2f(*(const LAS bf16_t*)(rcol + (4 * j + q) * rstride)); }
          const LAS float* m2c = (const LAS float*)(L + CS_M2F) + q * 16;
#pragma clang loop unroll(full)
          for (int i = 0; i < 64; ++i) {
              const float mine = -acc[i >> 2];
              float gi;
              switch (i & 3) { case 0: gi = __uint_as_float((unsigned)__builtin_amdgcn_update_dpp(0, (int)__float_as_uint(mine), 0x00, 0xF, 0xF, true)); break;
                               case 1: gi = __uint_as_float((unsigned)__builtin_amdgcn_update_dpp(0, (int)__float_as_uint(mine), 0x55, 0xF, 0xF, true)); break;
                               case 2: gi = __uint_as_float((unsigned)__builtin_amdgcn_update_dpp(0, (int)__float_as_uint(mine), 0xAA, 0xF, 0xF, true)); break;
                               default: gi = __uint_as_float((unsigned)__builtin_amdgcn_update_dpp(0, (int)__float_as_uint(mine), 0xFF, 0xF, 0xF, true)); break; }
#pragma unroll
              for (int j4 = (i >> 4); j4 < 4; ++j4) { const f32x4 m = *(const LAS f32x4*)(m2c + i * 64 + j4 * 4);
#pragma unroll
                  for (int e = 0; e < 4; ++e) if (4 * j4 + e >= (i >> 2)) acc[4 * j4 + e] += m[e] * gi; }
          }
#pragma unroll
          for (int j = 0; j < 16; ++j) *(LAS bf16_t*)(L + CS_GT + c * (CSP * 2) + (4 * j + q) * 2) = (bf16_t)f2bf(-acc[j]); }
        CS_BAR();
        unsigned char* outp = CHK + (size_t)cu * 32768;
        for (int job = C.wave; job < 16; job += NWAVES) { const int p = job >> 2, ti = (job >> 1) & 1, tj = job & 1;
            f32x16 acc;
            if (p == 0) {
                const LAS unsigned char* rp = L + CS_RT + (tj * 32 + r32) * (CSP * 2) + (ti * 32 + 4 * hi) * 2;
#pragma unroll
                for (int g = 0; g < 4; ++g) { const u32x2 u = *(const LAS u32x2*)(rp + g * 16); acc[4 * g] = bflo(u.x); acc[4 * g + 1] = bfhi(u.x); acc[4 * g + 2] = bflo(u.y); acc[4 * g + 3] = bfhi(u.y); }
                cs_mma(acc, L + CS_GT, L + CS_N2, ti, tj, r32, hi);
#pragma unroll
                for (int g = 0; g < 4; ++g) { u32x2 o; o.x = pk2(acc[4 * g], acc[4 * g + 1]); o.y = pk2(acc[4 * g + 2], acc[4 * g + 3]);
                    *(u32x2*)(outp + 8192 + (((tj * 4 + 2 * ti + (g >> 1)) * 64 + (g & 1) * 32 + r32) * 16) + hi * 8) = o; } }
            else if (p == 1) {
#pragma unroll
                for (int i = 0; i < 16; ++i) acc[i] = 0.f;
                cs_mma(acc, L + CS_KB, L + CS_RT, ti, tj, r32, hi);
                const int t = tj * 32 + r32;
#pragma unroll
                for (int reg = 0; reg < 16; ++reg) { const int i = ti * 32 + crow(reg, hi); acc[reg] = (i <= t) ? acc[reg] : 0.f; }
                cs_mma(acc, L + CS_GT + 64 * (CSP * 2), L + CS_N2, ti, tj, r32, hi);
                cs_store_t(L + CS_Z, acc, ti, tj, r32, hi); }
            else if (p == 2) {
#pragma unroll
                for (int i = 0; i < 16; ++i) acc[i] = 0.f;
                cs_mma(acc, L + CS_GT, L + CS_BHT, ti, tj, r32, hi);
                const int k = tj * 32 + r32; const float gl = ((const LAS float*)(L + CS_GL))[k];
#pragma unroll
                for (int reg = 0; reg < 16; ++reg) { const int cc = ti * 32 + crow(reg, hi); acc[reg] += (cc == k) ? gl : 0.f; }
#pragma unroll
                for (int g = 0; g < 4; ++g) { u32x2 o; o.x = pk2(acc[4 * g], acc[4 * g + 1]); o.y = pk2(acc[4 * g + 2], acc[4 * g + 3]);
                    *(u32x2*)(outp + (((tj * 4 + 2 * ti + (g >> 1)) * 64 + (g & 1) * 32 + r32) * 16) + hi * 8) = o; } }
            else {
                const LAS unsigned char* kp = L + CS_KHT + (tj * 32 + r32) * (CSP * 2) + (ti * 32 + 4 * hi) * 2;
#pragma unroll
                for (int g = 0; g < 4; ++g) { const u32x2 u = *(const LAS u32x2*)(kp + g * 16); acc[4 * g] = bflo(u.x); acc[4 * g + 1] = bfhi(u.x); acc[4 * g + 2] = bflo(u.y); acc[4 * g + 3] = bfhi(u.y); }
                cs_mma(acc, L + CS_GT + 64 * (CSP * 2), L + CS_BHT, ti, tj, r32, hi);
                cs_store_t(L + CS_U, acc, ti, tj, r32, hi); } }
        CS_BAR();
        { const int p = C.wave >> 2, ti = (C.wave >> 1) & 1, tj = C.wave & 1;
          f32x16 acc;
#pragma unroll
          for (int i = 0; i < 16; ++i) acc[i] = 0.f;
          cs_mma(acc, L + (p ? CS_U : CS_Z), L + CS_VMT, ti, tj, r32, hi);
          unsigned char* op = outp + (p ? 16384 : 24576) + ((ti * 2 + tj) * 64 + C.lane) * 32;
          u32x4 o0, o1; o0.x = pk2(acc[0], acc[1]); o0.y = pk2(acc[2], acc[3]); o0.z = pk2(acc[4], acc[5]); o0.w = pk2(acc[6], acc[7]);
          o1.x = pk2(acc[8], acc[9]); o1.y = pk2(acc[10], acc[11]); o1.z = pk2(acc[12], acc[13]); o1.w = pk2(acc[14], acc[15]);
          *(u32x4*)op = o0; *(u32x4*)(op + 16) = o1; }
        CS_BAR();
    }
}
__device__ __forceinline__ void phase_csb(const Ctx& C, const Args& A, int l) {
    if ((int)blockIdx.x >= CS_UNITS) { conv_items(C, A, l + 1, ((int)blockIdx.x - CS_UNITS) * NWAVES + C.wave, (C.G - CS_UNITS) * NWAVES, true, false, true); return; }
    const unsigned char* CHK = A.ws + WS_CHK;
    LAS unsigned char* L = C.lds;
    const int r32 = C.lane & 31, hi = C.lane >> 5;
    const bool isS = C.wave < 4; const int ti = (C.wave >> 1) & 1, tj = C.wave & 1;
    for (int unit = blockIdx.x; unit < CS_UNITS; unit += C.G) {
        const int d = unit & 1, h = (unit >> 1) % 12, b = unit / 24;
        float* Y = (float*)(A.ws + WS_Y) + (size_t)d * MROWS * 768;
        for (int i = C.tid; i < 2 * CS_MAT / 4; i += NTHR) ((LAS unsigned*)L)[i] = 0u;
        CS_BAR();
        bf16x8 afA[4], afB[4], afC[4]; u32x4 cA0, cA1, cB0, cB1, cC0, cC1;
#define CSB_LOAD(A4, C0, C1, ch_) do { const unsigned char* op_ = CHK + ((size_t)unit * CS_NCH + (ch_)) * 32768; \
            const unsigned char* am_ = op_ + (isS ? 0 : 8192) + (ti * 4 * 64 + C.lane) * 16;     \
            _Pragma("unroll") for (int ks = 0; ks < 4; ++ks) A4[ks] = *(const bf16x8*)(am_ + ks * 1024); \
            const unsigned char* cp_ = op_ + (isS ? 16384 : 24576) + ((ti * 2 + tj) * 64 + C.lane) * 32; C0 = *(const u32x4*)cp_; C1 = *(const u32x4*)(cp_ + 16); } while (0)
#define CSB_STEP(A4, C0, C1, ch_) do { \
            const LAS unsigned char* Sb = L + ((ch_) & 1) * CS_MAT; LAS unsigned char* Sn = L + (((ch_) + 1) & 1) * CS_MAT; \
            f32x16 acc; \
            acc[0] = bflo(C0.x); acc[1] = bfhi(C0.x); acc[2] = bflo(C0.y); acc[3] = bfhi(C0.y); acc[4] = bflo(C0.z); acc[5] = bfhi(C0.z); acc[6] = bflo(C0.w); acc[7] = bfhi(C0.w); \
            acc[8] = bflo(C1.x); acc[9] = bfhi(C1.x); acc[10] = bflo(C1.y); acc[11] = bfhi(C1.y); acc[12] = bflo(C1.z); acc[13] = bfhi(C1.z); acc[14] = bflo(C1.w); acc[15] = bfhi(C1.w); \
            const LAS unsigned char* bp = Sb + (tj * 32 + r32) * (CSP * 2) + hi * 16; \
            _Pragma("unroll") for (int ks = 0; ks < 4; ++ks) acc = __builtin_amdgcn_mfma_f32_32x32x16_bf16(A4[ks], *(const LAS bf16x8*)(bp + ks * 32), acc, 0, 0, 0); \
            if (isS) { cs_store_t(Sn, acc, ti, tj, r32, hi); }     \
            else {     \
                const int step0 = (ch_) * CS_L; const int sgn = d ? -1 : 1; \
                const int row0 = (step0 < CTXL) ? (NLAT + b * CTXL + (d ? CTXL - 1 - step0 : step0)) : (b * TT + (d ? TT - 1 - (step0 - CTXL) : step0 - CTXL)); \
                float* yp = Y + (size_t)(row0 + sgn * (ti * 32 + 4 * hi)) * 768 + h * 64 + tj * 32 + r32; const long ys = (long)sgn * 768; \
                _Pragma("unroll") for (int reg = 0; reg < 16; ++reg) yp[ys * ((reg & 3) + 8 * (reg >> 2))] = acc[reg]; } \
            CS_BAR(); } while (0)
        CSB_LOAD(afA, cA0, cA1, 0); CSB_LOAD(afB, cB0, cB1, 1);
        static_assert(CS_NCH % 3 == 0, "chunk loop is unrolled by three");
        for (int ch = 0; ch < CS_NCH; ch += 3) {
            if (ch == 0) CSB_LOAD(afC, cC0, cC1, 2);
            CSB_STEP(afA, cA0, cA1, ch);     if (ch + 3 < CS_NCH) CSB_LOAD(afA, cA0, cA1, ch + 3);
            CSB_STEP(afB, cB0, cB1, ch + 1); if (ch + 4 < CS_NCH) CSB_LOAD(afB, cB0, cB1, ch + 4);
            CSB_STEP(afC, cC0, cC1, ch + 2); if (ch + 5 < CS_NCH) CSB_LOAD(afC, cC0, cC1, ch + 5);
        }
        CS_BAR();
    }
#undef CSB_LOAD
#undef CSB_STEP
}

#undef CS_BAR
__device__ __forceinline__ void phase_ef2(const Ctx& C, const Args& A, int l) {
    const int i2 = l >> 1; unsigned char* ws = A.ws;
    const unsigned char* SCN = ws + WS_SCN; const float* Y0 = (const float*)(ws + WS_Y); const float* Y1 = Y0 + (size_t)MROWS * 768;
    const bf16_t* G = (const bf16_t*)(ws + WS_G); bf16_t* A2 = (bf16_t*)(ws + WS_A2);
    const float* rb = A.in[I_RBON] + (size_t)i2 * 768; const float* gg = A.in[I_GNG] + (size_t)i2 * 768; const float* gb = A.in[I_GNB] + (size_t)i2 * 768;
    for (int row = C.gw; row < MROWS; row += C.NGW) {
#pragma unroll
        for (int it = 0; it < 3; ++it) {
            const int c = it * 256 + 4 * C.lane, head = c >> 6, kx = c & 63;
            const f32x4 y = *(const f32x4*)(Y0 + (size_t)row * 768 + c) + *(const f32x4*)(Y1 + (size_t)row * 768 + c);
            const float mean = sum16((y[0] + y[1]) + (y[2] + y[3])) * (1.f / 64.f);
            const f32x4 dd = y - mean;
            const float var = sum16((dd[0] * dd[0] + dd[1] * dd[1]) + (dd[2] * dd[2] + dd[3] * dd[3])) * (1.f / 64.f);
            const float rstd = rsqrtf(var + GN_EPS);
            const unsigned char* base = SCN + (size_t)(row * 12 + head) * SC_REC + kx * 2;
            const f32x4 r = ld4bf_(base + SC_R), v = ld4bf_(base + SC_V), k0 = ld4bf_(base + SC_KR), k1 = ld4bf_(base + SC_KR + 256);
            const f32x4 rb4 = *(const f32x4*)(rb + c);
            const f32x4 t = r * (k0 + k1) * 0.5f * rb4;
            const float bs = sum16((t[0] + t[1]) + (t[2] + t[3]));
            const f32x4 yn = dd * rstd * *(const f32x4*)(gg + c) + *(const f32x4*)(gb + c);
            const f32x4 g = ld4bf(G + (size_t)row * 768 + c);
            st4bf(A2 + (size_t)row * DM + 256 + c, g * (yn + v * bs));
        }
    }
}

__device__ __forceinline__ void phase_of1(const Ctx& C, const Args& A, int l) {
    const int i2 = l >> 1; unsigned char* ws = A.ws;
    const bf16_t* P = (const bf16_t*)(ws + WS_P); bf16_t* A2 = (bf16_t*)(ws + WS_A2); bf16_t* VT = (bf16_t*)(ws + WS_VT);
    const float* lng = A.in[I_GLNG] + (size_t)i2 * 256; const float* lnb = A.in[I_GLNB] + (size_t)i2 * 256;
    const float* gws = A.in[I_GWS] + (size_t)i2 * 4 * 128 * 128; const float* gbs = A.in[I_GBS] + (size_t)i2 * 4 * 128;
    LAS bf16_t* vt = (LAS bf16_t*)C.lds;
    LAS bf16_t* uL = (LAS bf16_t*)C.lds;
    LAS bf16_t* vT = (LAS bf16_t*)(C.lds + 128 * 528);
    const int r32 = C.lane & 31, hi = C.lane >> 5;
    for (int u = blockIdx.x; u < 264; u += C.G) {
        const bool isctx = u >= 256; const int uc = u - 256;
        const int b = isctx ? (uc >> 1) : (u >> 6), pos0 = isctx ? (uc & 1) * 128 : (u & 63) * 128;
        const int row0 = isctx ? NLAT + b * CTXL + pos0 : b * TT + pos0, L0 = isctx ? pos0 : CTXL + pos0;
        for (int hh = 0; hh < 6; ++hh) {
#pragma unroll
            for (int i = 0; i < 4; ++i) { const int piece = C.tid + NTHR * i, r = piece >> 4, part = piece & 15;
                *(LAS u32x4*)(vt + r * 136 + part * 8) = *(const u32x4*)(P + (size_t)(row0 + r) * P_LD + 1536 + hh * 128 + part * 8); }
            __syncthreads();
#pragma unroll
            for (int i = 0; i < 4; ++i) { const int item = C.tid + NTHR * i, d = item >> 4, tg = item & 15; const LAS bf16_t* s = vt + (tg * 8) * 136 + d;
                u32x4 o; o.x = (unsigned)s[0] | ((unsigned)s[136] << 16); o.y = (unsigned)s[2 * 136] | ((unsigned)s[3 * 136] << 16);
                o.z = (unsigned)s[4 * 136] | ((unsigned)s[5 * 136] << 16); o.w = (unsigned)s[6 * 136] | ((unsigned)s[7 * 136] << 16);
                *(u32x4*)(VT + ((size_t)(b * 6 + hh) * 128 + d) * LKEYS + L0 + tg * 8) = o; }
            __syncthreads();
        }
        for (int r = C.wave; r < 128; r += NWAVES) {
            const int c4 = 4 * C.lane; const bf16_t* pr = P + (size_t)(row0 + r) * P_LD + 2304;
            const f32x4 ur = ld4bf(pr + c4), raw = ld4bf(pr + 256 + c4);
            { const f32x4 gu = {gelu_erf(ur[0]), gelu_erf(ur[1]), gelu_erf(ur[2]), gelu_erf(ur[3])}; u32x2 o; o.x = pk2(gu[0], gu[1]); o.y = pk2(gu[2], gu[3]); *(LAS u32x2*)(uL + r * 264 + c4) = o; }
            const f32x4 gv = {gelu_erf(raw[0]), gelu_erf(raw[1]), gelu_erf(raw[2]), gelu_erf(raw[3])};
            const float mean = wave_sum((gv[0] + gv[1]) + (gv[2] + gv[3])) * (1.f / 256.f); const f32x4 dd = gv - mean;
            const float var = wave_sum((dd[0] * dd[0] + dd[1] * dd[1]) + (dd[2] * dd[2] + dd[3] * dd[3])) * (1.f / 256.f); const float rstd = rsqrtf(var + LN_EPS);
            const f32x4 o = dd * rstd * *(const f32x4*)(lng + c4) + *(const f32x4*)(lnb + c4);
#pragma unroll
            for (int k = 0; k < 4; ++k) vT[(c4 + k) * 136 + r] = (bf16_t)f2bf(o[k]);
        }
        __syncthreads();
        {
            const int g = C.wave >> 1, cblk = C.wave & 1, cc = g * 64 + cblk * 32 + r32;
            for (int pblk = 0; pblk < 4; ++pblk) {
                f32x16 acc;
#pragma unroll
                for (int i = 0; i < 16; ++i) acc[i] = 0.f;
                const float* wrow = gws + ((size_t)g * 128 + pblk * 32 + r32) * 128 + 8 * hi;
#pragma unroll
                for (int ks = 0; ks < 8; ++ks) { const f32x4 w0 = *(const f32x4*)(wrow + ks * 16), w1 = *(const f32x4*)(wrow + ks * 16 + 4);
                    u32x4 au; au.x = pk2(w0[0], w0[1]); au.y = pk2(w0[2], w0[3]); au.z = pk2(w1[0], w1[1]); au.w = pk2(w1[2], w1[3]);
                    const bf16x8 bf = *(const LAS bf16x8*)(vT + cc * 136 + ks * 16 + 8 * hi);
                    acc = __builtin_amdgcn_mfma_f32_32x32x16_bf16(__builtin_bit_cast(bf16x8, au), bf, acc, 0, 0, 0); }
#pragma unroll
                for (int reg = 0; reg < 16; ++reg) { const int p = pblk * 32 + crow(reg, hi);
                    const float uu = bf2f(uL[p * 264 + cc]); const float mixed = acc[reg] + gbs[g * 128 + p];
                    uL[p * 264 + cc] = (bf16_t)f2bf(uu * mixed); }
            }
        }
        __syncthreads();
#pragma unroll
        for (int i = 0; i < 8; ++i) { const int piece = C.tid + NTHR * i, r = piece >> 5, part = piece & 31;
            *(u32x4*)(A2 + (size_t)(row0 + r) * DM + 768 + part * 8) = *(const LAS u32x4*)(uL + r * 264 + part * 8); }
        __syncthreads();
    }
}

__device__ __forceinline__ void phase_attn(const Ctx& C, const Args& A, int l) {
    const int i2 = l >> 1; unsigned char* ws = A.ws;
    const bf16_t* Q = (const bf16_t*)(ws + WS_Q); const bf16_t* KA = (const bf16_t*)(ws + WS_KA); const bf16_t* VT = (const bf16_t*)(ws + WS_VT); bf16_t* A2 = (bf16_t*)(ws + WS_A2);
    const float lam_init = 0.8f - 0.6f * expf(-0.3f * (float)l);
    float s1 = 0.f, s2 = 0.f;
    for (int j = 0; j < 64; ++j) { s1 += A.in[I_LQ1][i2 * 64 + j] * A.in[I_LK1][i2 * 64 + j]; s2 += A.in[I_LQ2][i2 * 64 + j] * A.in[I_LK2][i2 * 64 + j]; }
    const float lam = expf(s1) - expf(s2) + lam_init;
    const float* subg = A.in[I_SUBG] + (size_t)i2 * 128;
    const int r32 = C.lane & 31, hi = C.lane >> 5, map = C.wave >> 2, qw = C.wave & 3;
    LAS unsigned char* Kt = C.lds; LAS unsigned char* Vt = C.lds + 2 * 17408; LAS float* xch = (LAS float*)C.lds;
    const int NU = 1536 + (l == 1 ? 48 : 0);
    for (int n = C.vcu; n < NU; n += C.G) {
        int bh, qt; bool isctx = false;
        if (n < 1536) { const int round = n >> 8, slot = n & 255; bh = (slot >> 5) * 3 + (round >> 1); qt = (round & 1) * 32 + (slot & 31); }
        else { isctx = true; bh = (n - 1536) >> 1; qt = (n - 1536) & 1; }
        const int b = bh / 6, h = bh % 6;
        const int qrow0 = isctx ? NLAT + b * CTXL + qt * 128 : b * TT + qt * 128;
        const int NT = isctx ? CTXL / 64 : LKEYS / 64;
        const bf16_t* Kb = KA + (size_t)b * LKEYS * 768 + h * 128;
        const bf16_t* Vb = VT + (size_t)(b * 6 + h) * 128 * LKEYS;
        bf16x8 qf[4];
        { const bf16_t* qp = Q + (size_t)(qrow0 + qw * 32 + r32) * 768 + h * 128 + map * 64 + 8 * hi;
#pragma unroll
          for (int ks = 0; ks < 4; ++ks) qf[ks] = *(const bf16x8*)(qp + ks * 16); }
        f32x16 O[4];
#pragma unroll
        for (int d = 0; d < 4; ++d)
#pragma unroll
            for (int i = 0; i < 16; ++i) O[d][i] = 0.f;
        float m = 0.f, lsum = 0.f;
        u32x4 kreg[2], vreg[2];
#define AT_LOAD(t) do { _Pragma("unroll") for (int i = 0; i < 2; ++i) { const int piece = C.tid + NTHR * i; \
            kreg[i] = *(const u32x4*)(Kb + (size_t)((t) * 64 + (piece >> 4)) * 768 + (piece & 15) * 8); \
            vreg[i] = *(const u32x4*)(Vb + (size_t)(piece >> 3) * LKEYS + (t) * 64 + (piece & 7) * 8); } } while (0)
#define AT_STORE(bi) do { _Pragma("unroll") for (int i = 0; i < 2; ++i) { const int piece = C.tid + NTHR * i; \
            *(LAS u32x4*)(Kt + (bi) * 17408 + (piece >> 4) * 272 + (piece & 15) * 16) = kreg[i]; \
            LAS unsigned char* vd = Vt + (bi) * 17408 + (piece >> 3) * 136 + (piece & 7) * 16; \
            *(LAS u32x2*)vd = (u32x2){vreg[i].x, vreg[i].y}; *(LAS u32x2*)(vd + 8) = (u32x2){vreg[i].z, vreg[i].w}; } } while (0)
        AT_LOAD(0); AT_STORE(0); __syncthreads();
        for (int t = 0; t < NT; ++t) {
            if (t + 1 < NT) AT_LOAD(t + 1);
            const int bi = t & 1;
            const LAS unsigned char* kb = Kt + bi * 17408 + r32 * 272 + map * 128 + hi * 16;
            const LAS unsigned char* vb = Vt + bi * 17408 + r32 * 136 + hi * 8;
            bf16x8 kf[8];
#pragma unroll
            for (int ks = 0; ks < 4; ++ks) { kf[2 * ks] = *(const LAS bf16x8*)(kb + ks * 32); kf[2 * ks + 1] = *(const LAS bf16x8*)(kb + 32 * 272 + ks * 32); }
            u32x4 va[4], vc[4];
#define AT_LDV(dst, d) do { _Pragma("unroll") for (int kst = 0; kst < 4; ++kst) { const LAS unsigned char* vp = vb + (d) * (32 * 136) + kst * 32; \
                const u32x2 lo = *(const LAS u32x2*)vp, hh = *(const LAS u32x2*)(vp + 16); dst[kst] = (u32x4){lo.x, lo.y, hh.x, hh.y}; } } while (0)
#define AT_PV(src, d) do { _Pragma("unroll") for (int kst = 0; kst < 4; ++kst) O[d] = __builtin_amdgcn_mfma_f32_32x32x16_bf16(__builtin_bit_cast(bf16x8, src[kst]), pb[kst], O[d], 0, 0, 0); } while (0)
            AT_LDV(va, 0);
            __builtin_amdgcn_sched_barrier(0);
            f32x16 p0, p1;
            { const float nm = -m;
#pragma unroll
              for (int i = 0; i < 16; ++i) { p0[i] = nm; p1[i] = nm; } }
#pragma unroll
            for (int ks = 0; ks < 4; ++ks) { p0 = __builtin_amdgcn_mfma_f32_32x32x16_bf16(kf[2 * ks], qf[ks], p0, 0, 0, 0); p1 = __builtin_amdgcn_mfma_f32_32x32x16_bf16(kf[2 * ks + 1], qf[ks], p1, 0, 0, 0); }
            asm volatile("s_nop 15\n\ts_nop 7" : "+v"(p0), "+v"(p1));
            float mx = max3f(p0[0], p0[1], p1[0]), mx2 = max3f(p0[2], p0[3], p1[1]); mx = max3f(mx, p1[2], p1[3]);
#pragma unroll
            for (int i = 4; i < 16; i += 4) { mx = max3f(mx, p0[i], p0[i + 1]); mx2 = max3f(mx2, p0[i + 2], p0[i + 3]); mx = max3f(mx, p1[i], p1[i + 1]); mx2 = max3f(mx2, p1[i + 2], p1[i + 3]); }
            mx = fmaxf(mx, mx2);
            { auto rr = __builtin_amdgcn_permlane32_swap(__float_as_uint(mx), __float_as_uint(mx), false, false); mx = fmaxf(__uint_as_float(rr[0]), __uint_as_float(rr[1])); }
            if (t == 0 || __any(mx > 8.f)) { const float dl = (t == 0) ? mx : fmaxf(mx, 0.f); const float sc = __builtin_amdgcn_exp2f(-dl); lsum *= sc;
#pragma unroll
                for (int d = 0; d < 4; ++d)
#pragma unroll
                    for (int i = 0; i < 16; ++i) O[d][i] *= sc;
#pragma unroll
                for (int i = 0; i < 16; ++i) { p0[i] -= dl; p1[i] -= dl; }
                m += dl; }
            float ps = 0.f, ps2 = 0.f;
#pragma unroll
            for (int i = 0; i < 16; ++i) { p0[i] = __builtin_amdgcn_exp2f(p0[i]); p1[i] = __builtin_amdgcn_exp2f(p1[i]); ps += p0[i]; ps2 += p1[i]; }
            lsum += ps + ps2;
            bf16x8 pb[4];
            { u32x4 w; w.x = pk2(p0[0], p0[1]); w.y = pk2(p0[2], p0[3]); w.z = pk2(p0[4], p0[5]); w.w = pk2(p0[6], p0[7]); pb[0] = __builtin_bit_cast(bf16x8, w);
              w.x = pk2(p0[8], p0[9]); w.y = pk2(p0[10], p0[11]); w.z = pk2(p0[12], p0[13]); w.w = pk2(p0[14], p0[15]); pb[1] = __builtin_bit_cast(bf16x8, w);
              w.x = pk2(p1[0], p1[1]); w.y = pk2(p1[2], p1[3]); w.z = pk2(p1[4], p1[5]); w.w = pk2(p1[6], p1[7]); pb[2] = __builtin_bit_cast(bf16x8, w);
              w.x = pk2(p1[8], p1[9]); w.y = pk2(p1[10], p1[11]); w.z = pk2(p1[12], p1[13]); w.w = pk2(p1[14], p1[15]); pb[3] = __builtin_bit_cast(bf16x8, w); }
            __builtin_amdgcn_sched_barrier(0);
            AT_LDV(vc, 1); __builtin_amdgcn_sched_barrier(0); AT_PV(va, 0); __builtin_amdgcn_sched_barrier(0);
            AT_LDV(va, 2); __builtin_amdgcn_sched_barrier(0); AT_PV(vc, 1); __builtin_amdgcn_sched_barrier(0);
            AT_LDV(vc, 3); __builtin_amdgcn_sched_barrier(0); AT_PV(va, 2); __builtin_amdgcn_sched_barrier(0);
            AT_PV(vc, 3);
            if (t + 1 < NT) AT_STORE((t + 1) & 1);
            __syncthreads();
        }
#undef AT_LDV
#undef AT_PV
#undef AT_LOAD
#undef AT_STORE
        const float ltot = lsum + __shfl_xor(lsum, 32);
        const float invl = 1.f / ltot;
        if (map == 1) { const float f = lam * invl;
#pragma unroll
            for (int d = 0; d < 4; ++d)
#pragma unroll
                for (int i = 0; i < 16; ++i) xch[(qw * 64 + d * 16 + i) * 64 + C.lane] = O[d][i] * f; }
        __syncthreads();
        if (map == 0) { float ss = 0.f;
#pragma unroll
            for (int d = 0; d < 4; ++d)
#pragma unroll
                for (int i = 0; i < 16; ++i) { const float o = O[d][i] * invl - xch[(qw * 64 + d * 16 + i) * 64 + C.lane]; O[d][i] = o; ss += o * o; }
            ss += __shfl_xor(ss, 32);
            const float rn = rsqrtf(ss * (1.f / 128.f) + RMS_EPS) * (1.f - lam_init);
            bf16_t* orow = A2 + (size_t)(qrow0 + qw * 32 + r32) * DM + h * 128;
#pragma unroll
            for (int d = 0; d < 4; ++d)
#pragma unroll
                for (int g4 = 0; g4 < 4; ++g4) { const int dd = 32 * d + 8 * g4 + 4 * hi; const f32x4 sg = *(const f32x4*)(subg + dd);
                    const f32x4 v = {O[d][4 * g4] * rn * sg[0], O[d][4 * g4 + 1] * rn * sg[1], O[d][4 * g4 + 2] * rn * sg[2], O[d][4 * g4 + 3] * rn * sg[3]};
                    st4bf(orow + dd, v); } }
        __syncthreads();
    }
}

__device__ __forceinline__ void phase_rt(const Ctx& C, const Args& A, int l) {
    unsigned char* ws = A.ws; float* X = (float*)(ws + WS_X); bf16_t* H = (bf16_t*)(ws + WS_H); float* AFF = (float*)(ws + WS_AFF);
    const float* MOD = (const float*)(ws + WS_MOD) + (size_t)l * 5 * 6144;
    const float* lng = A.in[I_LNG] + (size_t)(l * 2 + 0) * DM; const float* lnb = A.in[I_LNB] + (size_t)(l * 2 + 0) * DM;
    LAS float* wrs = (LAS float*)C.lds;
    { const float* wr = A.in[I_WR] + (size_t)l * DM * 16; for (int i = C.tid; i < DM * 16; i += NTHR) wrs[(i & 15) * 1024 + (i >> 4)] = wr[i]; }
    __syncthreads();
    for (int row = C.gw; row < MROWS; row += C.NGW) {
        const float* md = MOD + row_mi(row) * 6144;
        f32x4 x[4]; float s = 0.f;
#pragma unroll
        for (int j = 0; j < 4; ++j) { x[j] = *(const f32x4*)(X + (size_t)row * DM + 4 * C.lane + 256 * j); s += (x[j][0] + x[j][1]) + (x[j][2] + x[j][3]); }
        const float mean = wave_sum(s) * (1.f / DM); float s2 = 0.f;
#pragma unroll
        for (int j = 0; j < 4; ++j) { x[j] = x[j] - mean; s2 += (x[j][0] * x[j][0] + x[j][1] * x[j][1]) + (x[j][2] * x[j][2] + x[j][3] * x[j][3]); }
        const float rstd = rsqrtf(wave_sum(s2) * (1.f / DM) + LN_EPS);
        float v[16];
#pragma unroll
        for (int e = 0; e < 16; ++e) v[e] = 0.f;
#pragma unroll
        for (int j = 0; j < 4; ++j) { const int col = 4 * C.lane + 256 * j;
            const f32x4 x1 = x[j] * rstd * *(const f32x4*)(lng + col) + *(const f32x4*)(lnb + col);
            *(f32x4*)(X + (size_t)row * DM + col) = x1;
            const f32x4 h = x1 * (*(const f32x4*)(md + 4 * DM + col) + 1.f) + *(const f32x4*)(md + 3 * DM + col);
            st4bf(H + (size_t)row * DM + col, h);
#pragma unroll
            for (int e = 0; e < 16; ++e) { const f32x4 w = *(const LAS f32x4*)(wrs + e * 1024 + col); v[e] += (h[0] * w[0] + h[1] * w[1]) + (h[2] * w[2] + h[3] * w[3]); }
            __builtin_amdgcn_sched_barrier(0); }
#pragma unroll
        for (int i = 0; i < 8; ++i) { const float send = (C.lane & 32) ? v[i] : v[i + 8], keep = (C.lane & 32) ? v[i + 8] : v[i]; v[i] = keep + __shfl_xor(send, 32); }
#pragma unroll
        for (int i = 0; i < 4; ++i) { const float send = (C.lane & 16) ? v[i] : v[i + 4], keep = (C.lane & 16) ? v[i + 4] : v[i]; v[i] = keep + __shfl_xor(send, 16); }
#pragma unroll
        for (int i = 0; i < 2; ++i) { const float send = (C.lane & 8) ? v[i] : v[i + 2], keep = (C.lane & 8) ? v[i + 2] : v[i]; v[i] = keep + __shfl_xor(send, 8); }
        { const float send = (C.lane & 4) ? v[0] : v[1], keep = (C.lane & 4) ? v[1] : v[0]; v[0] = keep + __shfl_xor(send, 4); }
        float z = v[0]; z += __shfl_xor(z, 1); z += __shfl_xor(z, 2);
        float mx = z;
#pragma unroll
        for (int o = 4; o < 64; o <<= 1) mx = fmaxf(mx, __shfl_xor(mx, o));
        const float ex = expf(z - mx); float sm = ex;
#pragma unroll
        for (int o = 4; o < 64; o <<= 1) sm += __shfl_xor(sm, o);
        if ((C.lane & 3) == 0) AFF[(size_t)row * 16 + (C.lane >> 2)] = ex / sm;
    }
}

__device__ __forceinline__ void phase_tk(const Ctx& C, const Args& A) {
    unsigned char* ws = A.ws; const float* AFF = (const float*)(ws + WS_AFF); int* SLOT = (int*)(ws + WS_SLOT); int* IDX = (int*)(ws + WS_IDX); float* GATE = (float*)(ws + WS_GATE);
    LAS unsigned* key = (LAS unsigned*)C.lds;
    LAS unsigned* hist = key + 8192;
    LAS unsigned* scn = hist + 256;
    LAS unsigned* wtot = scn + 256;
    LAS unsigned* bc = wtot + 8;
    for (int u = blockIdx.x; u < 128; u += C.G) {
        const bool isctx = u >= 64; const int uu = u & 63, b = uu >> 4, e = uu & 15;
        const int n = isctx ? CTXL : TT, cap = isctx ? CAP_C : CAP_L;
        const int row0 = isctx ? NLAT + b * CTXL : b * TT;
        const int slot0 = e * ESLOTS + (isctx ? 4 * CAP_L + b * CAP_C : b * CAP_L);
        for (int i = C.tid; i < n; i += NTHR) key[i] = __float_as_uint(AFF[(size_t)(row0 + i) * 16 + e]);
        unsigned prefix = 0u, pmask = 0u; int need = cap;
        for (int pass = 0; pass < 4; ++pass) {
            const int shift = 24 - 8 * pass;
            if (C.tid < 256) hist[C.tid] = 0u;
            __syncthreads();
            for (int i = C.tid; i < n; i += NTHR) { const unsigned k = key[i]; if ((k & pmask) == prefix) __hip_atomic_fetch_add(&hist[(k >> shift) & 255u], 1u, __ATOMIC_RELAXED, __HIP_MEMORY_SCOPE_WORKGROUP); }
            __syncthreads();
            if (C.tid < 256) scn[C.tid] = hist[C.tid];
            __syncthreads();
            for (int off = 1; off < 256; off <<= 1) {
                unsigned a = 0u; if (C.tid < 256 && C.tid + off < 256) a = scn[C.tid + off];
                __syncthreads();
                if (C.tid < 256) scn[C.tid] += a;
                __syncthreads();
            }
            if (C.tid < 256) { const unsigned above = (C.tid < 255) ? scn[C.tid + 1] : 0u;
                if (scn[C.tid] >= (unsigned)need && above < (unsigned)need) { bc[0] = (unsigned)C.tid; bc[1] = (unsigned)need - above; } }
            __syncthreads();
            prefix |= bc[0] << shift; pmask |= 255u << shift; need = (int)bc[1];
            __syncthreads();
        }
        const int per = (n + NTHR - 1) / NTHR; const int i0 = C.tid * per;
        unsigned cg = 0u, ce = 0u;
        for (int j = 0; j < per; ++j) { const int i = i0 + j; if (i < n) { const unsigned k = key[i]; cg += (k > prefix); ce += (k == prefix); } }
        unsigned pk = cg | (ce << 16), inc = pk;
#pragma unroll
        for (int o = 1; o < 64; o <<= 1) { const unsigned t = __shfl_up(inc, o); if (C.lane >= o) inc += t; }
        if (C.lane == 63) wtot[C.wave] = inc;
        __syncthreads();
        unsigned wbase = 0u;
        for (int w = 0; w < C.wave; ++w) wbase += wtot[w];
        const unsigned excl = wbase + inc - pk;
        unsigned rg = excl & 0xffffu, re = excl >> 16;
        const int ngt = cap - need;
        for (int j = 0; j < per; ++j) { const int i = i0 + j; if (i < n) { const unsigned k = key[i]; int pos = -1;
            if (k > prefix) { pos = (int)rg; ++rg; } else if (k == prefix) { if ((int)re < need) pos = ngt + (int)re; ++re; }
            const int row = row0 + i;
            if (pos >= 0) { IDX[slot0 + pos] = row; GATE[slot0 + pos] = __uint_as_float(k); SLOT[(size_t)row * 16 + e] = slot0 + pos; }
            else SLOT[(size_t)row * 16 + e] = -1; } }
        if (isctx && b == 0 && C.tid < ESLOTS - 4224) { IDX[e * ESLOTS + 4224 + C.tid] = 0; GATE[e * ESLOTS + 4224 + C.tid] = 0.f; }
        __syncthreads();
    }
}

__device__ __forceinline__ void phase_cb(const Ctx& C, const Args& A, int l) {
    unsigned char* ws = A.ws; float* X = (float*)(ws + WS_X); bf16_t* H = (bf16_t*)(ws + WS_H); const int* SLOT = (const int*)(ws + WS_SLOT); const bf16_t* YE = (const bf16_t*)(ws + WS_YE);
    const float* MOD = (const float*)(ws + WS_MOD) + (size_t)l * 5 * 6144; const float* MODN = MOD + 5 * 6144;
    const float* lng = A.in[I_LNG] + (size_t)(l * 2 + 1) * DM; const float* lnb = A.in[I_LNB] + (size_t)(l * 2 + 1) * DM;
    for (int row = C.gw; row < MROWS; row += C.NGW) {
        const int mi = row_mi(row); const float* md = MOD + mi * 6144;
        f32x4 acc[4];
#pragma unroll
        for (int j = 0; j < 4; ++j) acc[j] = (f32x4){0.f, 0.f, 0.f, 0.f};
        for (int e = 0; e < 16; ++e) { const int s = __builtin_amdgcn_readfirstlane(SLOT[(size_t)row * 16 + e]);
            if (s >= 0) {
#pragma unroll
                for (int j = 0; j < 4; ++j) acc[j] += ld4bf(YE + (size_t)s * DM + 4 * C.lane + 256 * j); } }
        f32x4 x[4]; float sm = 0.f;
#pragma unroll
        for (int j = 0; j < 4; ++j) { const int col = 4 * C.lane + 256 * j; x[j] = *(const f32x4*)(X + (size_t)row * DM + col) * ALPHA_DN + *(const f32x4*)(md + 5 * DM + col) * acc[j];
            sm += (x[j][0] + x[j][1]) + (x[j][2] + x[j][3]); }
        const float mean = wave_sum(sm) * (1.f / DM); float s2 = 0.f;
#pragma unroll
        for (int j = 0; j < 4; ++j) { x[j] = x[j] - mean; s2 += (x[j][0] * x[j][0] + x[j][1] * x[j][1]) + (x[j][2] * x[j][2] + x[j][3] * x[j][3]); }
        const float rstd = rsqrtf(wave_sum(s2) * (1.f / DM) + LN_EPS);
#pragma unroll
        for (int j = 0; j < 4; ++j) { const int col = 4 * C.lane + 256 * j;
            const f32x4 x2 = x[j] * rstd * *(const f32x4*)(lng + col) + *(const f32x4*)(lnb + col);
            *(f32x4*)(X + (size_t)row * DM + col) = x2;
            if (l < DEPTH - 1) { const float* mn = MODN + mi * 6144; st4bf(H + (size_t)row * DM + col, x2 * (*(const f32x4*)(mn + DM + col) + 1.f) + *(const f32x4*)(mn + col)); }
            else if (row < NLAT) *(f32x4*)(A.out + (size_t)row * DM + col) = x2; }
    }
}


#ifndef GEMM_NOINLINE
#define GEMM_NOINLINE 0
#endif
#if GEMM_NOINLINE
#define GEMM_FN __device__ __noinline__
#else
#define GEMM_FN __device__ __forceinline__
#endif
GEMM_FN void gphase_in(LAS unsigned char* lds, unsigned char* ws, int nN, int G) {
    pg8::Gemm g{(const bf16_t*)(ws + WS_H), (const bf16_t*)(ws + WS_WIN), DM}; pg8::Order<0> S; S.init(MROWS / 256, nN, G, (int)blockIdx.x, nullptr, 0);
    pg8::EpiBf16 E{(bf16_t*)(ws + WS_P), P_LD}; pg8::gemm_phase(lds, g, S, E); }
GEMM_FN void gphase_in_odd(LAS unsigned char* lds, unsigned char* ws, int G) {
    pg8::Gemm g{(const bf16_t*)(ws + WS_H), (const bf16_t*)(ws + WS_WIN), DM}; pg8::Order<0> S; S.init(MROWS / 256, D_IN_ODD / 256, G, (int)blockIdx.x, nullptr, 0);
    pg8::EpiOdd E{(bf16_t*)(ws + WS_P), (bf16_t*)(ws + WS_Q), (bf16_t*)(ws + WS_KA), (const float*)(ws + WS_ROPE)}; pg8::gemm_phase(lds, g, S, E); }
GEMM_FN void gphase_lora(LAS unsigned char* lds, unsigned char* ws, const float* d0, const float* a0, const float* kal, int G) {
    pg8::Gemm g{(const bf16_t*)(ws + WS_LIN), (const bf16_t*)(ws + WS_WLORA), LORA_K}; pg8::Order<0> S; S.init(MROWS / 256, LORA_N / 256, G, (int)blockIdx.x, nullptr, 0);
    pg8::EpiLora E{ws + WS_SCN, (bf16_t*)(ws + WS_G), d0, a0, kal}; pg8::gemm_phase(lds, g, S, E); }
GEMM_FN void gphase_out(LAS unsigned char* lds, unsigned char* ws, const float* modl, int G) {
    pg8::Gemm g{(const bf16_t*)(ws + WS_A2), (const bf16_t*)(ws + WS_WOUT), DM}; pg8::Order<0> S; S.init(MROWS / 256, DM / 256, G, (int)blockIdx.x, nullptr, 0);
    pg8::EpiRes E{(float*)(ws + WS_X), modl}; pg8::gemm_phase(lds, g, S, E); }
GEMM_FN void gphase_e1(LAS unsigned char* lds, unsigned char* ws, int G, int l) {
    pg8::Gemm g{(const bf16_t*)(ws + WS_H), (const bf16_t*)(ws + WS_WE13 + (size_t)(l & 1) * WE13_BYTES), DM}; pg8::Order<1> S; S.init(NEXP * 17, 4096 / 256, G, (int)blockIdx.x, (const int*)(ws + WS_IDX), (long)4096 * DM);
    pg8::EpiSwiGLU E{(bf16_t*)(ws + WS_HID)}; pg8::gemm_phase(lds, g, S, E); }
GEMM_FN void gphase_e2(LAS unsigned char* lds, unsigned char* ws, int G, int l) {
    pg8::Gemm g{(const bf16_t*)(ws + WS_HID), (const bf16_t*)(ws + WS_WE2 + (size_t)(l & 1) * WE2_BYTES), D_EXP}; pg8::Order<2> S; S.init(NEXP * 17, DM / 256, G, (int)blockIdx.x, nullptr, (long)DM * D_EXP);
    pg8::EpiYE E{(bf16_t*)(ws + WS_YE), (const float*)(ws + WS_GATE)}; pg8::gemm_phase(lds, g, S, E); }

constexpr int NSLOT = 13;
constexpr int NSTEP = 1 + DEPTH * NSLOT;
__global__ void __launch_bounds__(NTHR, 2) mk_fwd(Args KA) {
    extern __shared__ __attribute__((aligned(16))) unsigned char lds_raw[];
    volatile LAS unsigned* MISC = (volatile LAS unsigned*)((LAS unsigned char*)lds_raw + LDS_MISC);
    if (threadIdx.x < 16) MISC[threadIdx.x] = 0u;
    if (threadIdx.x == 0) { LAS unsigned long long* tb = (LAS unsigned long long*)((LAS unsigned char*)lds_raw + LDS_PTAB);
#pragma unroll
        for (int i = 0; i < 37; ++i) tb[i] = (unsigned long long)KA.in[i];
        tb[37] = (unsigned long long)KA.out; tb[38] = (unsigned long long)KA.ws; }
    __syncthreads();
    const int lo = KA.lo, hi = KA.hi;
    unsigned bar_x = 0;
    if (hi - lo > 1) { const XcdBarrier b0 = xcd_barrier_post((unsigned*)(KA.ws + WS_CTL), MISC); bar_x = b0.x; }
#ifndef PH_MASK
#define PH_MASK 0xFFFFFF
#endif
#ifndef REP_MASK
#define REP_MASK 0
#endif
#define PH_BIT(k) (((k) == 0) ? 0 : 1 + ((k) - 1) % NSLOT + (((k) - 1) % NSLOT >= 2 && ((k) - 1) % NSLOT <= 3 && odd ? 12 : 0))
#define RUN(k, ...) do { if (((PH_MASK >> PH_BIT(k)) & 1) && lo <= (k) && (k) < hi) { const int nrep = ((REP_MASK >> PH_BIT(k)) & 1) ? 2 : 1; \
        _Pragma("unroll 1") for (int rep = 0; rep < nrep; ++rep) { \
        Ctx C; mkctx(C, (LAS unsigned char*)lds_raw); Args A; ldargs(A, (LAS unsigned char*)lds_raw); unsigned char* ws = A.ws; \
        const float* MODL = (const float*)(ws + WS_MOD) + (size_t)l * 5 * 6144; (void)MODL; \
        __VA_ARGS__; if ((k) + 1 < hi || rep + 1 < nrep) { XcdBarrier bar; bar.bar = (unsigned*)(ws + WS_CTL); bar.x = bar_x; bar.st = MISC; xcd_barrier(bar); } } } } while (0)
    { const bool odd = false; const int l = 0; RUN(0, phase_init(C, A)); }
#pragma unroll 1
    for (int l = 0; l < DEPTH; ++l) {
        const int sb = 1 + l * NSLOT; const bool odd = l & 1;
        RUN(sb + 0, { phase_conv(C, A, l); if (l == 0) phase_modh(C, A, 0); });
        if (odd) { RUN(sb + 1, gphase_in_odd(C.lds, ws, C.G)); } else { RUN(sb + 1, gphase_in(C.lds, ws, D_IN_EVEN_PAD / 256, C.G)); }
        if (!odd) {
            RUN(sb + 2, phase_ef1(C, A, l));
            RUN(sb + 3, { const int i2 = l >> 1; gphase_lora(C.lds, ws, A.in[I_D0] + (size_t)i2 * 2 * 768, A.in[I_A0] + (size_t)i2 * 2 * 768, A.in[I_KAL] + (size_t)i2 * 768, C.G); });
#if CHUNKED_SCAN
            RUN(sb + 4, phase_csa(C, A));
            RUN(sb + 5, phase_csb(C, A, l));
#else
            RUN(sb + 4, phase_scan(C, A));
#endif
            RUN(sb + 6, phase_ef2(C, A, l));
        } else {
            RUN(sb + 2, phase_of1(C, A, l));
            RUN(sb + 3, phase_attn(C, A, l));
        }
        RUN(sb + 7, gphase_out(C.lds, ws, MODL, C.G));
        RUN(sb + 8, phase_rt(C, A, l));
        RUN(sb + 9, phase_tk(C, A));
        RUN(sb + 10, gphase_e1(C.lds, ws, C.G, l));
        RUN(sb + 11, gphase_e2(C.lds, ws, C.G, l));
        RUN(sb + 12, phase_cb(C, A, l));
    }
#undef RUN
}

#ifdef PHASE_PROBE
#define PROBE_PRE extern __shared__ __attribute__((aligned(16))) unsigned char lds_raw[]; Ctx C; mkctx(C, (LAS unsigned char*)lds_raw); unsigned char* ws = A.ws; (void)ws;
__global__ void __launch_bounds__(NTHR, 2) pr_init(Args A) { PROBE_PRE phase_init(C, A); }
__global__ void __launch_bounds__(NTHR, 2) pr_conv(Args A) { PROBE_PRE phase_conv(C, A, A.lo); }
__global__ void __launch_bounds__(NTHR, 2) pr_modh(Args A) { PROBE_PRE phase_modh(C, A, A.lo); }
__global__ void __launch_bounds__(NTHR, 2) pr_ef1(Args A) { PROBE_PRE phase_ef1(C, A, A.lo); }
__global__ void __launch_bounds__(NTHR, 2) pr_scan(Args A) { PROBE_PRE phase_scan(C, A); }
__global__ void __launch_bounds__(NTHR, 2) pr_ef2(Args A) { PROBE_PRE phase_ef2(C, A, A.lo); }
__global__ void __launch_bounds__(NTHR, 2) pr_csa(Args A) { PROBE_PRE phase_csa(C, A); }
__global__ void __launch_bounds__(NTHR, 2) pr_csb(Args A) { PROBE_PRE phase_csb(C, A, A.lo); }
__global__ void __launch_bounds__(NTHR, 2) pr_of1(Args A) { PROBE_PRE phase_of1(C, A, A.lo); }
__global__ void __launch_bounds__(NTHR, 2) pr_attn(Args A) { PROBE_PRE phase_attn(C, A, A.lo); }
__global__ void __launch_bounds__(NTHR, 2) pr_rt(Args A) { PROBE_PRE phase_rt(C, A, A.lo); }
__global__ void __launch_bounds__(NTHR, 2) pr_tk(Args A) { PROBE_PRE phase_tk(C, A); }
__global__ void __launch_bounds__(NTHR, 2) pr_cb(Args A) { PROBE_PRE phase_cb(C, A, A.lo); }
__global__ void __launch_bounds__(NTHR, 2) pr_gemm_in(Args A) { PROBE_PRE pg8::Gemm g{(const bf16_t*)(ws + WS_H), (const bf16_t*)(ws + WS_WIN), DM}; pg8::Order<0> S; S.init(MROWS / 256, A.lo, C.G, (int)blockIdx.x, nullptr, 0);
                      pg8::EpiBf16 E{(bf16_t*)(ws + WS_P), P_LD}; pg8::gemm_phase(C.lds, g, S, E); }
__global__ void __launch_bounds__(NTHR, 2) pr_gemm_lora(Args A) { PROBE_PRE pg8::Gemm g{(const bf16_t*)(ws + WS_LIN), (const bf16_t*)(ws + WS_WLORA), LORA_K}; pg8::Order<0> S; S.init(MROWS / 256, LORA_N / 256, C.G, (int)blockIdx.x, nullptr, 0);
                          const int i2 = A.lo; pg8::EpiLora E{ws + WS_SCN, (bf16_t*)(ws + WS_G), A.in[I_D0] + (size_t)i2 * 2 * 768, A.in[I_A0] + (size_t)i2 * 2 * 768, A.in[I_KAL] + (size_t)i2 * 768};
                          pg8::gemm_phase(C.lds, g, S, E); }
__global__ void __launch_bounds__(NTHR, 2) pr_gemm_out(Args A) { PROBE_PRE pg8::Gemm g{(const bf16_t*)(ws + WS_A2), (const bf16_t*)(ws + WS_WOUT), DM}; pg8::Order<0> S; S.init(MROWS / 256, DM / 256, C.G, (int)blockIdx.x, nullptr, 0);
                      pg8::EpiRes E{(float*)(ws + WS_X), (const float*)(ws + WS_MOD)}; pg8::gemm_phase(C.lds, g, S, E); }
__global__ void __launch_bounds__(NTHR, 2) pr_gemm_e1(Args A) { PROBE_PRE pg8::Gemm g{(const bf16_t*)(ws + WS_H), (const bf16_t*)(ws + WS_WE13), DM}; pg8::Order<1> S; S.init(NEXP * 17, 4096 / 256, C.G, (int)blockIdx.x, (const int*)(ws + WS_IDX), (long)4096 * DM);
                      pg8::EpiSwiGLU E{(bf16_t*)(ws + WS_HID)}; pg8::gemm_phase(C.lds, g, S, E); }
__global__ void __launch_bounds__(NTHR, 2) pr_gemm_e2(Args A) { PROBE_PRE pg8::Gemm g{(const bf16_t*)(ws + WS_HID), (const bf16_t*)(ws + WS_WE2), D_EXP}; pg8::Order<2> S; S.init(NEXP * 17, DM / 256, C.G, (int)blockIdx.x, nullptr, (long)DM * D_EXP);
                       pg8::EpiYE E{(bf16_t*)(ws + WS_YE), (const float*)(ws + WS_GATE)}; pg8::gemm_phase(C.lds, g, S, E); }
#endif

extern "C" void kernel_launch(void* const* d_in, const int* in_sizes, int n_in, void* d_out, int out_size, void* d_ws, size_t ws_size, hipStream_t stream) {
    static int grid = 0;
    if (grid == 0) {
        if (n_in != 37 || out_size != NLAT * DM || ws_size < WS_END) { fprintf(stderr, "kernel_launch: unexpected shapes: n_in %d out %d ws %zu (need %zu)\n", n_in, out_size, ws_size, (size_t)WS_END); grid = -1; return; }
        int dev = 0, cus = 0, per_cu = 0;
        if (hipGetDevice(&dev) != hipSuccess || hipDeviceGetAttribute(&cus, hipDeviceAttributeMultiprocessorCount, dev) != hipSuccess) { grid = -1; return; }
        if (hipFuncSetAttribute((const void*)mk_fwd, hipFuncAttributeMaxDynamicSharedMemorySize, LDS_BYTES) != hipSuccess) { fprintf(stderr, "kernel_launch: hipFuncSetAttribute failed\n"); grid = -1; return; }
        if (hipOccupancyMaxActiveBlocksPerMultiprocessor(&per_cu, (const void*)mk_fwd, NTHR, LDS_BYTES) != hipSuccess || per_cu < 1) fprintf(stderr, "kernel_launch: occupancy query reports %d\n", per_cu);
        (void)hipGetLastError();
        grid = cus;
    }
    if (grid < 0) return;
    (void)hipMemsetAsync((char*)d_ws + WS_CTL, 0, CTL_BYTES, stream);
    Args a{};
    for (int i = 0; i < 37; ++i) a.in[i] = (const float*)d_in[i];
    a.out = (float*)d_out; a.ws = (unsigned char*)d_ws;
#if MK_MULTI
    for (int k = 0; k < NSTEP; ++k) {
        if (k >= 1) { const int l = (k - 1) / NSLOT, s = (k - 1) % NSLOT; if ((l & 1) && (s >= 4 && s <= 6)) continue; if (!(l & 1) && !CHUNKED_SCAN && s == 5) continue; }
        a.lo = k; a.hi = k + 1;
        hipLaunchKernelGGL(mk_fwd, dim3(grid), dim3(NTHR), LDS_BYTES, stream, a);
    }
#else
    a.lo = 0; a.hi = NSTEP;
    hipLaunchKernelGGL(mk_fwd, dim3(grid), dim3(NTHR), LDS_BYTES, stream, a);
#endif
    const hipError_t le = hipPeekAtLastError();
    if (le != hipSuccess) fprintf(stderr, "kernel_launch: launch failed: %s\n", hipGetErrorName(le));
}
```

Baseline: 13.57 ms.

## Add expert-aware GEMM schedule, skip half-empty tail tiles, swizzle scan and attention LDS

Expert GEMMs get a new XCD-aware tile order that groups each expert's full tiles and handles the 17th per-expert tile, which is only half filled, separately. For that tile the second-half MFMAs and epilogue stores are skipped. The chunked RWKV scan now XOR-swizzles its transposed LDS tiles and pads the cumsum stride to reduce bank conflicts. The attention V tile is laid out so each fragment is one 16-byte LDS read instead of two 8-byte reads. Risks include schedule coverage errors if G is not a multiple of 256, extra branch divergence, and the scan's temporary segment buffer moving to another LDS region.

```diff
diff --git a/kernel.hip b/kernel.hip
--- a/kernel.hip
+++ b/kernel.hip
@@ -168,7 +168,7 @@
 __host__ __device__ __forceinline__ int lds_byte(int r, int c) { const int st = (r >> 4) * 2 + (c >> 5), rr = r & 15, cc = c & 31, ob = rr * 64 + cc * 2; return st * 1024 + (ob ^ (((ob >> 9) & 1) << 5)); }
 __host__ __device__ __forceinline__ void stage_rc(int b, int& R, int& C) { const int st = b / 1024, sb = b % 1024, swz = sb ^ (((sb >> 9) & 1) << 5); R = (st >> 1) * 16 + swz / 64; C = (st & 1) * 32 + (swz % 64) / 2; }
 
-struct Unit { int pm, pn; };
+struct Unit { int pm, pn, hf; };
 struct Gemm { const bf16_t* A; const bf16_t* Bt; int K; };
 
 template <int MODE> struct Order {
@@ -178,10 +178,25 @@
         const long L = (long)i * G + c; if (L >= nwg) return false;
         int wgid = (int)L; { const int q = nwg / NXCD, r = nwg % NXCD, xcd = wgid % NXCD, off = wgid / NXCD; wgid = (xcd < r ? xcd * (q + 1) : r * (q + 1) + (xcd - r) * q) + off; }
         const int nig = WGM * nN, gid = wgid / nig, fm = gid * WGM, gsz = (nM - fm) < WGM ? (nM - fm) : WGM;
-        u.pm = fm + ((wgid % nig) % gsz); u.pn = (wgid % nig) / gsz; return true;
+        u.pm = fm + ((wgid % nig) % gsz); u.pn = (wgid % nig) / gsz; u.hf = (MODE != 0 && (u.pm % 17) == 16) ? 1 : 0; return true;
     }
     __device__ __forceinline__ unsigned arow(const Unit& u, int r) const { if (MODE == 1) return (unsigned)idx[u.pm * BM + r]; return (unsigned)(u.pm * BM + r); }
     __device__ __forceinline__ long bbase(const Unit& u, int K) const { long o = (long)u.pn * BM * K; if (MODE != 0) o += (long)(u.pm / 17) * bstride; return o; }
+};
+
+template <int MODE> struct OrderExp {
+    int nN, G, c0; const int* idx; long bstride;
+    __device__ __forceinline__ void init(int nN_, int G_, int c_, const int* idx_, long bstride_) { nN = nN_; G = G_; c0 = c_; idx = idx_; bstride = bstride_; }
+    __device__ __forceinline__ bool next(int i0, Unit& u) const {
+        const int v = i0 * G + c0, i = v >> 8, c = v & 255;
+        const int x = c & 7, slot = c >> 3, per = 32 / nN, nfull = 256 / (8 * per);
+        if (i > nfull) return false;
+        if (i < nfull) { u.pn = slot / per; const int f = (i * 8 + x) * per + (slot % per); u.pm = (f >> 4) * 17 + (f & 15); u.hf = 0; return true; }
+        if (i == nfull && slot < 2 * nN) { u.pn = slot >> 1; u.pm = (x * 2 + (slot & 1)) * 17 + 16; u.hf = 1; return true; }
+        return false;
+    }
+    __device__ __forceinline__ unsigned arow(const Unit& u, int r) const { if (MODE == 1) return (unsigned)idx[u.pm * BM + r]; return (unsigned)(u.pm * BM + r); }
+    __device__ __forceinline__ long bbase(const Unit& u, int K) const { return (long)u.pn * BM * K + (long)(u.pm / 17) * bstride; }
 };
 
 template <class Epi, class Sched>
@@ -212,6 +227,7 @@
 #define PG8_ROWOFFS(dst, u, tq) do { _Pragma("unroll") for (int _i = 0; _i < 2; ++_i) { int _R, _C; stage_rc((tq) * 16 + _i * 8192, _R, _C); _Pragma("unroll") for (int _h = 0; _h < 2; ++_h) dst[_h][_i] = (S.arow(u, _h * HALF + _R) * (unsigned)K + (unsigned)_C) * 2u; } } while (0)
     Unit cur, nxt; int ui = 0;
     if (!S.next(0, cur)) return;
+    float zf = 0.f; asm volatile("" : "+v"(zf));
     f32x4 acc[2][2][4][2];
 #pragma unroll
     for (int a = 0; a < 2; ++a)
@@ -220,7 +236,7 @@
 #pragma unroll
             for (int m = 0; m < 4; ++m)
 #pragma unroll
-                for (int n = 0; n < 2; ++n) acc[a][b][m][n] = (f32x4){0.f, 0.f, 0.f, 0.f};
+                for (int n = 0; n < 2; ++n) acc[a][b][m][n] = (f32x4){zf, zf, zf, zf};
     bf16x8 At[4][2], B0[2][2], B1[2][2];
     unsigned vcur[2][2];
     PG8_ROWOFFS(vcur, cur, tid);
@@ -243,11 +259,11 @@
             PG8_WAIT_V(8); PG8_WAIT_L(0); PG8_BAR; PG8_MMA(0, 0, At, B0); PG8_MMA(0, 1, At, B1); PG8_BAR; PG8_SCHED;
             if (last && has_next) { int tq = tid; asm volatile("" : "+v"(tq)); PG8_ROWOFFS(vcur, nxt, tq); }
             PG8_LDA(At, 0, 1); PG8_STAGE(PG8_SB(0, 0), b2, voffB); PG8_STAGE(PG8_SB(0, 1), b2 + hstep, voffB); PG8_STAGE(PG8_SA(0, 0), a2, vcur[0]);
-            PG8_WAIT_V(8); PG8_WAIT_L(0); PG8_BAR; PG8_MMA(1, 0, At, B0); PG8_MMA(1, 1, At, B1); PG8_BAR; PG8_SCHED;
+            PG8_WAIT_V(8); PG8_WAIT_L(0); PG8_BAR; if (!cur.hf) { PG8_MMA(1, 0, At, B0); PG8_MMA(1, 1, At, B1); } PG8_BAR; PG8_SCHED;
             PG8_LDB(B0, 1, 0); PG8_LDB(B1, 1, 1); PG8_SCHED; PG8_LDA(At, 1, 0); PG8_STAGE(PG8_SA(0, 1), a2, vcur[1]);
             PG8_WAIT_V(8); PG8_WAIT_L(0); PG8_BAR; PG8_MMA(0, 0, At, B0); PG8_MMA(0, 1, At, B1); PG8_BAR; PG8_SCHED;
             PG8_LDA(At, 1, 1); PG8_STAGE(PG8_SB(1, 0), b3, voffB); PG8_STAGE(PG8_SB(1, 1), b3 + hstep, voffB); PG8_STAGE(PG8_SA(1, 0), a3, vcur[0]);
-            PG8_WAIT_V(8); PG8_WAIT_L(0); PG8_BAR; PG8_MMA(1, 0, At, B0); PG8_MMA(1, 1, At, B1); PG8_BAR; PG8_SCHED;
+            PG8_WAIT_V(8); PG8_WAIT_L(0); PG8_BAR; if (!cur.hf) { PG8_MMA(1, 0, At, B0); PG8_MMA(1, 1, At, B1); } PG8_BAR; PG8_SCHED;
         }
         if (wr == 0) PG8_BAR;
         { int tz = tid; asm volatile("" : "+v"(tz)); const int ln = tz & 63; E(acc, cur, wr, wc, ln & 15, ln >> 4); }
@@ -259,7 +275,7 @@
 #pragma unroll
                 for (int m = 0; m < 4; ++m)
 #pragma unroll
-                    for (int n = 0; n < 2; ++n) acc[a][b][m][n] = (f32x4){0.f, 0.f, 0.f, 0.f};
+                    for (int n = 0; n < 2; ++n) acc[a][b][m][n] = (f32x4){zf, zf, zf, zf};
         cur = nxt; cB = nB; ++ui;
         if (wr == 1) PG8_BAR;
     }
@@ -353,7 +369,7 @@
     __device__ __forceinline__ void operator()(const f32x4 (&acc)[2][2][4][2], const Unit& u, int wr, int wc, int fr, int fq) const {
         const int row0 = u.pm * BM + wr * 64 + fr, f0 = u.pn * HALF + wc * 32 + 4 * fq;
 #pragma unroll
-        for (int ai = 0; ai < 2; ++ai)
+        for (int ai = 0; ai < 2; ++ai) if (ai == 0 || !u.hf)
 #pragma unroll
             for (int m = 0; m < 4; ++m) { bf16_t* rowp = HID + (size_t)(row0 + ai * HALF + m * 16) * D_EXP + f0;
 #pragma unroll
@@ -368,7 +384,7 @@
     __device__ __forceinline__ void operator()(const f32x4 (&acc)[2][2][4][2], const Unit& u, int wr, int wc, int fr, int fq) const {
         const int row0 = u.pm * BM + wr * 64 + fr, col0 = u.pn * BM + wc * 32 + 4 * fq;
 #pragma unroll
-        for (int ai = 0; ai < 2; ++ai)
+        for (int ai = 0; ai < 2; ++ai) if (ai == 0 || !u.hf)
 #pragma unroll
             for (int m = 0; m < 4; ++m) { const int row = row0 + ai * HALF + m * 16; const float gt = gate[row]; bf16_t* rowp = YE + (size_t)row * DM + col0;
 #pragma unroll
@@ -518,7 +534,8 @@
     conv_items(C, A, l, C.gw, C.NGW, !early, true, !early);
     if (!odd) {
         u32x4* z = (u32x4*)(WIN + (size_t)D_IN_EVEN * DM);
-        for (int i = blockIdx.x * NTHR + C.tid; i < (D_IN_EVEN_PAD - D_IN_EVEN) * DM / 8; i += C.G * NTHR) z[i] = (u32x4){0u, 0u, 0u, 0u};
+        unsigned zz = 0u; asm volatile("" : "+v"(zz));
+        for (int i = blockIdx.x * NTHR + C.tid; i < (D_IN_EVEN_PAD - D_IN_EVEN) * DM / 8; i += C.G * NTHR) z[i] = (u32x4){zz, zz, zz, zz};
         bf16_t* WL = (bf16_t*)(ws + WS_WLORA);
         const float* dup = A.in[I_DUP] + (size_t)i2 * 2 * 64 * 768; const float* aup = A.in[I_AUP] + (size_t)i2 * 2 * 64 * 768; const float* gup = A.in[I_GUP] + (size_t)i2 * 128 * 768;
         for (int i = blockIdx.x * NTHR + C.tid; i < LORA_N * LORA_K; i += C.G * NTHR) {
@@ -696,10 +713,12 @@
 constexpr int CS_Z = CS_M2F, CS_U = CS_M2F + CS_MAT;
 constexpr int CS_GL = CS_GT + 2 * CS_MAT;
 static_assert(CS_GL + 256 <= LDS_MISC, "chunked-scan LDS map");
+template <bool SWZB = false>
 __device__ __forceinline__ void cs_mma(f32x16& acc, const LAS unsigned char* Am, const LAS unsigned char* Bm, int ti, int tj, int r32, int hi) {
-    const LAS unsigned char* ap = Am + (ti * 32 + r32) * (CSP * 2) + hi * 16; const LAS unsigned char* bp = Bm + (tj * 32 + r32) * (CSP * 2) + hi * 16;
-#pragma unroll
-    for (int ks = 0; ks < 4; ++ks) acc = __builtin_amdgcn_mfma_f32_32x32x16_bf16(*(const LAS bf16x8*)(ap + ks * 32), *(const LAS bf16x8*)(bp + ks * 32), acc, 0, 0, 0);
+    const LAS unsigned char* ap = Am + (ti * 32 + r32) * (CSP * 2) + hi * 16; const int brow = tj * 32 + r32; const LAS unsigned char* bp = Bm + brow * (CSP * 2);
+    const int sw = SWZB ? ((brow >> 3) & 7) : 0;
+#pragma unroll
+    for (int ks = 0; ks < 4; ++ks) acc = __builtin_amdgcn_mfma_f32_32x32x16_bf16(*(const LAS bf16x8*)(ap + ks * 32), *(const LAS bf16x8*)(bp + (((ks * 2 + hi) ^ sw) * 16)), acc, 0, 0, 0);
 }
 __device__ __forceinline__ void cs_store_t(LAS unsigned char* Om, const f32x16& acc, int ti, int tj, int r32, int hi) {
     LAS unsigned char* op = Om + (tj * 32 + r32) * (CSP * 2) + (ti * 32 + 4 * hi) * 2;
@@ -723,7 +742,7 @@
     if ((int)blockIdx.x < CS_UNITS * CS_NCH) CSA_LOAD((int)blockIdx.x);
     for (int cu = blockIdx.x; cu < CS_UNITS * CS_NCH; cu += C.G) {
         LAS float* csf = (LAS float*)(L + CS_M2F);
-        LAS float* seg = (LAS float*)(L + CS_M1T);
+        LAS float* seg = (LAS float*)(L + CS_N2);
         { const int k = C.tid & 63, sg = C.tid >> 6;
 #pragma unroll
           for (int j = 1; j < 8; ++j) lwv[j] += lwv[j - 1];
@@ -733,7 +752,7 @@
 #pragma unroll
           for (int s2 = 0; s2 < 8; ++s2) { const float v = seg[s2 * 64 + k]; off += (s2 < sg) ? v : 0.f; tot += v; }
 #pragma unroll
-          for (int j = 0; j < 8; ++j) csf[(8 * sg + j) * 64 + k] = lwv[j] + off;
+          for (int j = 0; j < 8; ++j) csf[(8 * sg + j) * 65 + k] = lwv[j] + off;
           if (sg == 7) ((LAS float*)(L + CS_GL))[k] = __expf(tot); }
         CS_BAR();
         { const int t = C.tid >> 3, k0 = (C.tid & 7) * 8;
@@ -741,7 +760,7 @@
 #pragma unroll
           for (int j = 0; j < 8; ++j) { const unsigned pkk = j < 2 ? ukk.x : j < 4 ? ukk.y : j < 6 ? ukk.z : ukk.w, pb = j < 2 ? ub.x : j < 4 ? ub.y : j < 6 ? ub.z : ub.w, pkr = j < 2 ? ukr.x : j < 4 ? ukr.y : j < 6 ? ukr.z : ukr.w, pr = j < 2 ? ur.x : j < 4 ? ur.y : j < 6 ? ur.z : ur.w;
               const float kkv = (j & 1) ? bfhi(pkk) : bflo(pkk), bv = (j & 1) ? bfhi(pb) : bflo(pb), krv = (j & 1) ? bfhi(pkr) : bflo(pkr), rv = (j & 1) ? bfhi(pr) : bflo(pr);
-              const float cst = csf[t * 64 + k0 + j], csp = t > 0 ? csf[(t - 1) * 64 + k0 + j] : 0.f, csl = csf[63 * 64 + k0 + j];
+              const float cst = csf[t * 65 + k0 + j], csp = t > 0 ? csf[(t - 1) * 65 + k0 + j] : 0.f, csl = csf[63 * 65 + k0 + j];
               const float einv = __expf(-cst), el = __expf(csl - cst);
               wt[j] = kkv * __expf(csp); kb[j] = krv * einv; bb[j] = bv * einv; rt[j] = rv * __expf(cst); bh[j] = bv * el; kh[j] = krv * el; }
           u32x4 o;
@@ -750,8 +769,9 @@
           o.x = pk2(bb[0], bb[1]); o.y = pk2(bb[2], bb[3]); o.z = pk2(bb[4], bb[5]); o.w = pk2(bb[6], bb[7]); *(LAS u32x4*)(L + CS_BB + t * (CSP * 2) + k0 * 2) = o;
           o.x = pk2(rt[0], rt[1]); o.y = pk2(rt[2], rt[3]); o.z = pk2(rt[4], rt[5]); o.w = pk2(rt[6], rt[7]); *(LAS u32x4*)(L + CS_RT + t * (CSP * 2) + k0 * 2) = o;
 #pragma unroll
-          for (int j = 0; j < 8; ++j) { *(LAS bf16_t*)(L + CS_BHT + (k0 + j) * (CSP * 2) + t * 2) = (bf16_t)f2bf(bh[j]); *(LAS bf16_t*)(L + CS_KHT + (k0 + j) * (CSP * 2) + t * 2) = (bf16_t)f2bf(kh[j]);
-              const unsigned pv = j < 2 ? uv.x : j < 4 ? uv.y : j < 6 ? uv.z : uv.w; *(LAS bf16_t*)(L + CS_VMT + (k0 + j) * (CSP * 2) + t * 2) = (bf16_t)((j & 1) ? (pv >> 16) : (pv & 0xffffu)); } }
+          for (int j = 0; j < 8; ++j) { const int to = ((((t >> 3) ^ ((k0 >> 3) & 7)) * 8) + (t & 7)) * 2;
+              *(LAS bf16_t*)(L + CS_BHT + (k0 + j) * (CSP * 2) + to) = (bf16_t)f2bf(bh[j]); *(LAS bf16_t*)(L + CS_KHT + (k0 + j) * (CSP * 2) + to) = (bf16_t)f2bf(kh[j]);
+              const unsigned pv = j < 2 ? uv.x : j < 4 ? uv.y : j < 6 ? uv.z : uv.w; *(LAS bf16_t*)(L + CS_VMT + (k0 + j) * (CSP * 2) + to) = (bf16_t)((j & 1) ? (pv >> 16) : (pv & 0xffffu)); } }
         if (cu + C.G < CS_UNITS * CS_NCH) CSA_LOAD(cu + C.G);
         CS_BAR();
         for (int job = C.wave; job < 12; job += NWAVES) { const int p = job >> 2, ti = (job >> 1) & 1, tj = job & 1;
@@ -817,7 +837,7 @@
             else if (p == 2) {
 #pragma unroll
                 for (int i = 0; i < 16; ++i) acc[i] = 0.f;
-                cs_mma(acc, L + CS_GT, L + CS_BHT, ti, tj, r32, hi);
+                cs_mma<true>(acc, L + CS_GT, L + CS_BHT, ti, tj, r32, hi);
                 const int k = tj * 32 + r32; const float gl = ((const LAS float*)(L + CS_GL))[k];
 #pragma unroll
                 for (int reg = 0; reg < 16; ++reg) { const int cc = ti * 32 + crow(reg, hi); acc[reg] += (cc == k) ? gl : 0.f; }
@@ -825,17 +845,17 @@
                 for (int g = 0; g < 4; ++g) { u32x2 o; o.x = pk2(acc[4 * g], acc[4 * g + 1]); o.y = pk2(acc[4 * g + 2], acc[4 * g + 3]);
                     *(u32x2*)(outp + (((tj * 4 + 2 * ti + (g >> 1)) * 64 + (g & 1) * 32 + r32) * 16) + hi * 8) = o; } }
             else {
-                const LAS unsigned char* kp = L + CS_KHT + (tj * 32 + r32) * (CSP * 2) + (ti * 32 + 4 * hi) * 2;
-#pragma unroll
-                for (int g = 0; g < 4; ++g) { const u32x2 u = *(const LAS u32x2*)(kp + g * 16); acc[4 * g] = bflo(u.x); acc[4 * g + 1] = bfhi(u.x); acc[4 * g + 2] = bflo(u.y); acc[4 * g + 3] = bfhi(u.y); }
-                cs_mma(acc, L + CS_GT + 64 * (CSP * 2), L + CS_BHT, ti, tj, r32, hi);
+                const int krow = tj * 32 + r32; const LAS unsigned char* kp = L + CS_KHT + krow * (CSP * 2) + hi * 8;
+#pragma unroll
+                for (int g = 0; g < 4; ++g) { const u32x2 u = *(const LAS u32x2*)(kp + (((ti * 4 + g) ^ ((krow >> 3) & 7)) * 16)); acc[4 * g] = bflo(u.x); acc[4 * g + 1] = bfhi(u.x); acc[4 * g + 2] = bflo(u.y); acc[4 * g + 3] = bfhi(u.y); }
+                cs_mma<true>(acc, L + CS_GT + 64 * (CSP * 2), L + CS_BHT, ti, tj, r32, hi);
                 cs_store_t(L + CS_U, acc, ti, tj, r32, hi); } }
         CS_BAR();
         { const int p = C.wave >> 2, ti = (C.wave >> 1) & 1, tj = C.wave & 1;
           f32x16 acc;
 #pragma unroll
           for (int i = 0; i < 16; ++i) acc[i] = 0.f;
-          cs_mma(acc, L + (p ? CS_U : CS_Z), L + CS_VMT, ti, tj, r32, hi);
+          cs_mma<true>(acc, L + (p ? CS_U : CS_Z), L + CS_VMT, ti, tj, r32, hi);
           unsigned char* op = outp + (p ? 16384 : 24576) + ((ti * 2 + tj) * 64 + C.lane) * 32;
           u32x4 o0, o1; o0.x = pk2(acc[0], acc[1]); o0.y = pk2(acc[2], acc[3]); o0.z = pk2(acc[4], acc[5]); o0.w = pk2(acc[6], acc[7]);
           o1.x = pk2(acc[8], acc[9]); o1.y = pk2(acc[10], acc[11]); o1.z = pk2(acc[12], acc[13]); o1.w = pk2(acc[14], acc[15]);
@@ -1013,20 +1033,19 @@
             vreg[i] = *(const u32x4*)(Vb + (size_t)(piece >> 3) * LKEYS + (t) * 64 + (piece & 7) * 8); } } while (0)
 #define AT_STORE(bi) do { _Pragma("unroll") for (int i = 0; i < 2; ++i) { const int piece = C.tid + NTHR * i; \
             *(LAS u32x4*)(Kt + (bi) * 17408 + (piece >> 4) * 272 + (piece & 15) * 16) = kreg[i]; \
-            LAS unsigned char* vd = Vt + (bi) * 17408 + (piece >> 3) * 136 + (piece & 7) * 16; \
-            *(LAS u32x2*)vd = (u32x2){vreg[i].x, vreg[i].y}; *(LAS u32x2*)(vd + 8) = (u32x2){vreg[i].z, vreg[i].w}; } } while (0)
+            LAS unsigned char* vd = Vt + (bi) * 18432 + (piece >> 3) * 144 + ((piece & 7) >> 1) * 32 + (piece & 1) * 8; \
+            *(LAS u32x2*)vd = (u32x2){vreg[i].x, vreg[i].y}; *(LAS u32x2*)(vd + 16) = (u32x2){vreg[i].z, vreg[i].w}; } } while (0)
         AT_LOAD(0); AT_STORE(0); __syncthreads();
         for (int t = 0; t < NT; ++t) {
             if (t + 1 < NT) AT_LOAD(t + 1);
             const int bi = t & 1;
             const LAS unsigned char* kb = Kt + bi * 17408 + r32 * 272 + map * 128 + hi * 16;
-            const LAS unsigned char* vb = Vt + bi * 17408 + r32 * 136 + hi * 8;
+            const LAS unsigned char* vb = Vt + bi * 18432 + r32 * 144 + hi * 16;
             bf16x8 kf[8];
 #pragma unroll
             for (int ks = 0; ks < 4; ++ks) { kf[2 * ks] = *(const LAS bf16x8*)(kb + ks * 32); kf[2 * ks + 1] = *(const LAS bf16x8*)(kb + 32 * 272 + ks * 32); }
             u32x4 va[4], vc[4];
-#define AT_LDV(dst, d) do { _Pragma("unroll") for (int kst = 0; kst < 4; ++kst) { const LAS unsigned char* vp = vb + (d) * (32 * 136) + kst * 32; \
-                const u32x2 lo = *(const LAS u32x2*)vp, hh = *(const LAS u32x2*)(vp + 16); dst[kst] = (u32x4){lo.x, lo.y, hh.x, hh.y}; } } while (0)
+#define AT_LDV(dst, d) do { _Pragma("unroll") for (int kst = 0; kst < 4; ++kst) dst[kst] = *(const LAS u32x4*)(vb + (d) * (32 * 144) + kst * 32); } while (0)
 #define AT_PV(src, d) do { _Pragma("unroll") for (int kst = 0; kst < 4; ++kst) O[d] = __builtin_amdgcn_mfma_f32_32x32x16_bf16(__builtin_bit_cast(bf16x8, src[kst]), pb[kst], O[d], 0, 0, 0); } while (0)
             AT_LDV(va, 0);
             __builtin_amdgcn_sched_barrier(0);
@@ -1252,11 +1271,11 @@
     pg8::Gemm g{(const bf16_t*)(ws + WS_A2), (const bf16_t*)(ws + WS_WOUT), DM}; pg8::Order<0> S; S.init(MROWS / 256, DM / 256, G, (int)blockIdx.x, nullptr, 0);
     pg8::EpiRes E{(float*)(ws + WS_X), modl}; pg8::gemm_phase(lds, g, S, E); }
 GEMM_FN void gphase_e1(LAS unsigned char* lds, unsigned char* ws, int G, int l) {
-    pg8::Gemm g{(const bf16_t*)(ws + WS_H), (const bf16_t*)(ws + WS_WE13 + (size_t)(l & 1) * WE13_BYTES), DM}; pg8::Order<1> S; S.init(NEXP * 17, 4096 / 256, G, (int)blockIdx.x, (const int*)(ws + WS_IDX), (long)4096 * DM);
-    pg8::EpiSwiGLU E{(bf16_t*)(ws + WS_HID)}; pg8::gemm_phase(lds, g, S, E); }
+    pg8::Gemm g{(const bf16_t*)(ws + WS_H), (const bf16_t*)(ws + WS_WE13 + (size_t)(l & 1) * WE13_BYTES), DM}; pg8::EpiSwiGLU E{(bf16_t*)(ws + WS_HID)};
+    pg8::OrderExp<1> S; S.init(4096 / 256, G, (int)blockIdx.x, (const int*)(ws + WS_IDX), (long)4096 * DM); pg8::gemm_phase(lds, g, S, E); }
 GEMM_FN void gphase_e2(LAS unsigned char* lds, unsigned char* ws, int G, int l) {
-    pg8::Gemm g{(const bf16_t*)(ws + WS_HID), (const bf16_t*)(ws + WS_WE2 + (size_t)(l & 1) * WE2_BYTES), D_EXP}; pg8::Order<2> S; S.init(NEXP * 17, DM / 256, G, (int)blockIdx.x, nullptr, (long)DM * D_EXP);
-    pg8::EpiYE E{(bf16_t*)(ws + WS_YE), (const float*)(ws + WS_GATE)}; pg8::gemm_phase(lds, g, S, E); }
+    pg8::Gemm g{(const bf16_t*)(ws + WS_HID), (const bf16_t*)(ws + WS_WE2 + (size_t)(l & 1) * WE2_BYTES), D_EXP}; pg8::EpiYE E{(bf16_t*)(ws + WS_YE), (const float*)(ws + WS_GATE)};
+    pg8::OrderExp<2> S; S.init(DM / 256, G, (int)blockIdx.x, nullptr, (long)DM * D_EXP); pg8::gemm_phase(lds, g, S, E); }
 
 constexpr int NSLOT = 13;
 constexpr int NSTEP = 1 + DEPTH * NSLOT;
```

After: 13.45 ms. No clear change (-0.9%).
